# Kernel tuning notes

Measured on AMD Instinct MI355X. Metric: run time of the kernel, lower is better.

Reference implementation:

```python
"""Hybrid parallel-head-group backbone for a diffusion / flow-matching generator over latent tokens.

Four trunk layers. Each layer: adaLN-modulated RMSNorm -> one combined input projection whose columns are
partitioned among three parallel token mixers (windowed GQA with sinks and 2-D axial rotary, bidirectional S5
diagonal complex SSM with GLU, chunked gMLP spatial gating) -> concatenation over head groups -> one output
projection -> gated residual; then adaLN-modulated RMSNorm -> gated ConvFFN (depthwise width-3 conv) -> gated
residual. Context tokens form an un-noised prefix run through the same weights (modulated by c_ctx) that only
read context; latent tokens read context + latent. Final RMSNorm on the latent stream.

Inputs: x (BATCH, SEQ, D_MODEL), c (BATCH, D_MODEL), ctx (BATCH, CTX_LEN, D_MODEL), c_ctx (D_MODEL,),
per-layer weights stacked on a leading DEPTH axis. Output: (BATCH, SEQ, D_MODEL).
"""
import math
import jax
import jax.numpy as jnp
from jax import lax

D_MODEL = 2048
BATCH = 4
SEQ = 4096
DEPTH = 4

CTX_LEN = 256
GRID_W = 64
D_MIX = D_MODEL
ATTN_W = D_MIX // 2
SSM_W = D_MIX // 4
GMLP_W = D_MIX - ATTN_W - SSM_W
HEAD_DIM = 64
N_HEADS = ATTN_W // HEAD_DIM
GQA_RATIO = 8
N_KV_HEADS = N_HEADS // GQA_RATIO
KV_W = N_KV_HEADS * HEAD_DIM
WINDOW = 128
ATTN_BLOCK = 128
ROPE_BASE = 10000.0
SSM_GROUP = 16
SSM_GROUPS = SSM_W // SSM_GROUP
SSM_STATE = 64
DT_MIN = 0.001
DT_MAX = 0.1
GMLP_CHUNK = 128
GMLP_GROUP_W = 128
GMLP_GROUPS = GMLP_W // GMLP_GROUP_W
D_FF = ((8 * D_MODEL // 3 + 255) // 256) * 256
CONV_W = 3
N_MOD = 6
NORM_EPS = 1e-6
OFF_K = ATTN_W
OFF_V = OFF_K + KV_W
OFF_S = OFF_V + KV_W
OFF_GU = OFF_S + SSM_W
OFF_GV = OFF_GU + GMLP_W
N_IN = OFF_GV + GMLP_W


def rms_norm(x, g):
    xf = x.astype(jnp.float32)
    y = xf * lax.rsqrt(jnp.mean(xf * xf, axis=-1, keepdims=True) + NORM_EPS)
    return (y * g.astype(jnp.float32)).astype(x.dtype)


def layer_norm(x, g, b):
    xf = x.astype(jnp.float32)
    mu = jnp.mean(xf, axis=-1, keepdims=True)
    var = jnp.mean(jnp.square(xf - mu), axis=-1, keepdims=True)
    return ((xf - mu) * lax.rsqrt(var + NORM_EPS) * g.astype(jnp.float32) + b.astype(jnp.float32)).astype(x.dtype)


def modulate(h, shift, scale):
    return h * (1 + scale) + shift


def axial_rope_angles(rows):
    row = jnp.repeat(jnp.arange(rows), GRID_W)
    col = jnp.tile(jnp.arange(GRID_W), rows)
    n_freq = HEAD_DIM // 4
    inv_freq = ROPE_BASE ** (-jnp.arange(n_freq, dtype=jnp.float32) / n_freq)
    ang = jnp.stack([row, col], axis=-1).astype(jnp.float32)[:, :, None] * inv_freq
    return jnp.cos(ang), jnp.sin(ang)


def apply_rope(x, cos, sin):
    b, l, h, _ = x.shape
    xr = x.astype(jnp.float32).reshape(b, l, h, 2, 2, HEAD_DIM // 4)
    x1, x2 = xr[..., 0, :], xr[..., 1, :]
    cs, sn = cos[None, :, None], sin[None, :, None]
    out = jnp.stack([x1 * cs - x2 * sn, x1 * sn + x2 * cs], axis=-2)
    return out.reshape(b, l, h, HEAD_DIM).astype(x.dtype)


def window_attention(q, k, v, kc, vc, sink):
    b, l, _, _ = q.shape
    nb = l // ATTN_BLOCK
    n_c = kc.shape[1]
    scale = HEAD_DIM ** -0.5
    qb = q.reshape(b, nb, ATTN_BLOCK, N_KV_HEADS, GQA_RATIO, HEAD_DIM)
    pad = ((0, 0), (ATTN_BLOCK, ATTN_BLOCK), (0, 0), (0, 0))

    def band(t):
        tb = jnp.pad(t, pad).reshape(b, nb + 2, ATTN_BLOCK, N_KV_HEADS, HEAD_DIM)
        return jnp.concatenate([tb[:, :-2], tb[:, 1:-1], tb[:, 2:]], axis=2)

    kw, vw = band(k), band(v)
    s_win = jnp.einsum('bnqkgd,bnjkd->bnkgqj', qb, kw).astype(jnp.float32) * scale
    blk = jnp.arange(nb)[:, None, None]
    qpos = blk * ATTN_BLOCK + jnp.arange(ATTN_BLOCK)[None, :, None]
    kpos = (blk - 1) * ATTN_BLOCK + jnp.arange(3 * ATTN_BLOCK)[None, None, :]
    mask = (jnp.abs(kpos - qpos) <= WINDOW) & (kpos >= 0) & (kpos < l)
    s_win = jnp.where(mask[None, :, None, None], s_win, -jnp.inf)
    s_ctx = jnp.einsum('bnqkgd,bckd->bnkgqc', qb, kc).astype(jnp.float32) * scale
    s_sink = jnp.broadcast_to(sink.astype(jnp.float32).reshape(1, 1, N_KV_HEADS, GQA_RATIO, 1, 1),
                              s_win.shape[:-1] + (1,))
    p = jax.nn.softmax(jnp.concatenate([s_win, s_ctx, s_sink], axis=-1), axis=-1).astype(v.dtype)
    nw = 3 * ATTN_BLOCK
    o = (jnp.einsum('bnkgqj,bnjkd->bnqkgd', p[..., :nw], vw)
         + jnp.einsum('bnkgqc,bckd->bnqkgd', p[..., nw:nw + n_c], vc))
    return o.reshape(b, l, N_HEADS * HEAD_DIM)


def context_attention(qc, kc, vc, sink):
    b, n, _, _ = qc.shape
    qg = qc.reshape(b, n, N_KV_HEADS, GQA_RATIO, HEAD_DIM)
    s = jnp.einsum('bqkgd,bjkd->bkgqj', qg, kc).astype(jnp.float32) * HEAD_DIM ** -0.5
    s_sink = jnp.broadcast_to(sink.astype(jnp.float32).reshape(1, N_KV_HEADS, GQA_RATIO, 1, 1), s.shape[:-1] + (1,))
    p = jax.nn.softmax(jnp.concatenate([s, s_sink], axis=-1), axis=-1).astype(vc.dtype)
    o = jnp.einsum('bkgqj,bjkd->bqkgd', p[..., :n], vc)
    return o.reshape(b, n, N_HEADS * HEAD_DIM)


def s5_discretize(lam_re, lam_im, log_dt, b_re, b_im):
    lam_re = lam_re.astype(jnp.float32)
    lam_im = lam_im.astype(jnp.float32)
    dt = jnp.exp(log_dt.astype(jnp.float32))[:, None]
    mag = jnp.exp(lam_re * dt)
    a_re = mag * jnp.cos(lam_im * dt)
    a_im = mag * jnp.sin(lam_im * dt)
    den = lam_re * lam_re + lam_im * lam_im
    n_re = a_re - 1.0
    f_re = (n_re * lam_re + a_im * lam_im) / den
    f_im = (a_im * lam_re - n_re * lam_im) / den
    b_re = b_re.astype(jnp.float32)
    b_im = b_im.astype(jnp.float32)
    bb_re = f_re[..., None] * b_re - f_im[..., None] * b_im
    bb_im = f_re[..., None] * b_im + f_im[..., None] * b_re
    return a_re, a_im, bb_re, bb_im


def complex_affine_combine(e1, e2):
    a1r, a1i, b1r, b1i = e1
    a2r, a2i, b2r, b2i = e2
    return (a2r * a1r - a2i * a1i, a2r * a1i + a2i * a1r,
            a2r * b1r - a2i * b1i + b2r, a2r * b1i + a2i * b1r + b2i)


def s5_states(u, disc, h0, reverse):
    a_re, a_im, bb_re, bb_im = disc
    bu_re = jnp.einsum('gph,bngh->bngp', bb_re, u)
    bu_im = jnp.einsum('gph,bngh->bngp', bb_im, u)
    if h0 is not None:
        h_re, h_im = h0
        first = -1 if reverse else 0
        bu_re = bu_re.at[:, first].add(a_re * h_re - a_im * h_im)
        bu_im = bu_im.at[:, first].add(a_re * h_im + a_im * h_re)
    shape = bu_re.shape
    elems = (jnp.broadcast_to(a_re, shape), jnp.broadcast_to(a_im, shape), bu_re, bu_im)
    _, _, s_re, s_im = lax.associative_scan(complex_affine_combine, elems, reverse=reverse, axis=1)
    return s_re, s_im


def s5_readout(s_re, s_im, c_re, c_im):
    return jnp.einsum('ghp,bngp->bngh', c_re, s_re) - jnp.einsum('ghp,bngp->bngh', c_im, s_im)


def s5_glu(y, w_glu, b_glu):
    g = jax.nn.gelu(y)
    return g * jax.nn.sigmoid(g @ w_glu + b_glu)


def s5_mixer(u, uc, lam_re, lam_im, log_dt, b_re, b_im, c_re, c_im, d_skip, w_glu, b_glu, ctx_out):
    dtype = u.dtype
    bsz, n, _ = u.shape
    n_c = uc.shape[1]
    u4 = u.astype(jnp.float32).reshape(bsz, n, SSM_GROUPS, SSM_GROUP)
    uc4 = uc.astype(jnp.float32).reshape(bsz, n_c, SSM_GROUPS, SSM_GROUP)
    d4 = d_skip.astype(jnp.float32).reshape(SSM_GROUPS, SSM_GROUP)
    y = d4 * u4
    yc = d4 * uc4 if ctx_out else None
    for direction, rev in enumerate((False, True)):
        disc = s5_discretize(lam_re[direction], lam_im[direction], log_dt[direction], b_re[direction], b_im[direction])
        cr = c_re[direction].astype(jnp.float32)
        ci = c_im[direction].astype(jnp.float32)
        sc_re, sc_im = s5_states(uc4, disc, None, rev)
        end = 0 if rev else -1
        s_re, s_im = s5_states(u4, disc, (sc_re[:, end], sc_im[:, end]), rev)
        y = y + s5_readout(s_re, s_im, cr, ci)
        if ctx_out:
            yc = yc + s5_readout(sc_re, sc_im, cr, ci)
    out = s5_glu(y.reshape(bsz, n, SSM_W).astype(dtype), w_glu, b_glu)
    out_c = s5_glu(yc.reshape(bsz, n_c, SSM_W).astype(dtype), w_glu, b_glu) if ctx_out else None
    return out, out_c


def gmlp_spatial_gate(gu, gv, ln_g, ln_b, w_s, b_s):
    bsz, n, _ = gu.shape
    u = jax.nn.gelu(gu)
    v = layer_norm(jax.nn.gelu(gv), ln_g, ln_b)
    vch = v.reshape(bsz, n // GMLP_CHUNK, GMLP_CHUNK, GMLP_GROUPS, GMLP_GROUP_W)
    mixed = jnp.einsum('gij,bnjgc->bnigc', w_s, vch) + b_s.T[None, None, :, :, None]
    return u * mixed.reshape(bsz, n, GMLP_W)


def conv_ffn(h, w_up, conv_w, conv_b, w_down):
    n = h.shape[1]
    up = h @ w_up
    gate, val = up[..., :D_FF], up[..., D_FF:]
    half = CONV_W // 2
    gp = jnp.pad(gate, ((0, 0), (half, half), (0, 0)))
    gate = sum(gp[:, j:j + n] * conv_w[j] for j in range(CONV_W)) + conv_b
    return (jax.nn.silu(gate) * val) @ w_down


def setup_inputs(seed: int = 0) -> dict:
    key = jax.random.key(seed)
    ks = iter(jax.random.split(key, 40))

    def nrm(shape, std):
        return std * jax.random.normal(next(ks), shape, jnp.float32)

    x = nrm((BATCH, SEQ, D_MODEL), 1.0)
    c = nrm((BATCH, D_MODEL), 1.0)
    ctx = nrm((BATCH, CTX_LEN, D_MODEL), 1.0)
    c_ctx = nrm((D_MODEL,), 1.0)
    w_ada = nrm((DEPTH, D_MODEL, N_MOD * D_MODEL), 0.5 * D_MODEL ** -0.5)
    b_ada = nrm((DEPTH, N_MOD * D_MODEL), 0.02)
    g_mix = 1.0 + nrm((DEPTH, D_MODEL), 0.02)
    g_ffn = 1.0 + nrm((DEPTH, D_MODEL), 0.02)
    w_in = nrm((DEPTH, D_MODEL, N_IN), D_MODEL ** -0.5)
    w_out = nrm((DEPTH, D_MIX, D_MODEL), D_MIX ** -0.5)
    attn_sink = nrm((DEPTH, N_HEADS), 0.5)
    ssm_shape = (DEPTH, 2, SSM_GROUPS, SSM_STATE)
    ssm_lambda_re = -0.5 + nrm(ssm_shape, 0.01)
    ssm_lambda_im = math.pi * jnp.arange(SSM_STATE, dtype=jnp.float32) + nrm(ssm_shape, 0.01)
    ssm_log_dt = jax.random.uniform(next(ks), (DEPTH, 2, SSM_GROUPS), jnp.float32,
                                    minval=math.log(DT_MIN), maxval=math.log(DT_MAX))
    ssm_b_re = nrm((DEPTH, 2, SSM_GROUPS, SSM_STATE, SSM_GROUP), SSM_GROUP ** -0.5)
    ssm_b_im = nrm((DEPTH, 2, SSM_GROUPS, SSM_STATE, SSM_GROUP), SSM_GROUP ** -0.5)
    ssm_c_re = nrm((DEPTH, 2, SSM_GROUPS, SSM_GROUP, SSM_STATE), SSM_STATE ** -0.5)
    ssm_c_im = nrm((DEPTH, 2, SSM_GROUPS, SSM_GROUP, SSM_STATE), SSM_STATE ** -0.5)
    ssm_d = nrm((DEPTH, SSM_W), 1.0)
    ssm_w_glu = nrm((DEPTH, SSM_W, SSM_W), SSM_W ** -0.5)
    ssm_b_glu = nrm((DEPTH, SSM_W), 0.02)
    gmlp_ln_g = 1.0 + nrm((DEPTH, GMLP_W), 0.02)
    gmlp_ln_b = nrm((DEPTH, GMLP_W), 0.02)
    gmlp_w_s = nrm((DEPTH, GMLP_GROUPS, GMLP_CHUNK, GMLP_CHUNK), 0.5 * GMLP_CHUNK ** -0.5)
    gmlp_b_s = 1.0 + nrm((DEPTH, GMLP_GROUPS, GMLP_CHUNK), 0.02)
    ffn_w_up = nrm((DEPTH, D_MODEL, 2 * D_FF), D_MODEL ** -0.5)
    ffn_conv_w = nrm((DEPTH, CONV_W, D_FF), CONV_W ** -0.5)
    ffn_conv_b = nrm((DEPTH, D_FF), 0.02)
    ffn_w_down = nrm((DEPTH, D_FF, D_MODEL), D_FF ** -0.5)
    g_final = 1.0 + nrm((D_MODEL,), 0.02)
    return {'x': x, 'c': c, 'ctx': ctx, 'c_ctx': c_ctx, 'w_ada': w_ada, 'b_ada': b_ada,
            'g_mix': g_mix, 'g_ffn': g_ffn, 'w_in': w_in, 'w_out': w_out, 'attn_sink': attn_sink,
            'ssm_lambda_re': ssm_lambda_re, 'ssm_lambda_im': ssm_lambda_im, 'ssm_log_dt': ssm_log_dt,
            'ssm_b_re': ssm_b_re, 'ssm_b_im': ssm_b_im, 'ssm_c_re': ssm_c_re, 'ssm_c_im': ssm_c_im,
            'ssm_d': ssm_d, 'ssm_w_glu': ssm_w_glu, 'ssm_b_glu': ssm_b_glu,
            'gmlp_ln_g': gmlp_ln_g, 'gmlp_ln_b': gmlp_ln_b, 'gmlp_w_s': gmlp_w_s, 'gmlp_b_s': gmlp_b_s,
            'ffn_w_up': ffn_w_up, 'ffn_conv_w': ffn_conv_w, 'ffn_conv_b': ffn_conv_b, 'ffn_w_down': ffn_w_down,
            'g_final': g_final}


def reference(x, c, ctx, c_ctx, w_ada, b_ada, g_mix, g_ffn, w_in, w_out, attn_sink,
              ssm_lambda_re, ssm_lambda_im, ssm_log_dt, ssm_b_re, ssm_b_im, ssm_c_re, ssm_c_im,
              ssm_d, ssm_w_glu, ssm_b_glu, gmlp_ln_g, gmlp_ln_b, gmlp_w_s, gmlp_b_s,
              ffn_w_up, ffn_conv_w, ffn_conv_b, ffn_w_down, g_final):
    b, l, _ = x.shape
    n_c = ctx.shape[1]
    rows = l // GRID_W
    cos, sin = axial_rope_angles(rows)
    xc = ctx
    act_c = jax.nn.silu(c)
    act_cc = jax.nn.silu(c_ctx)
    for i in range(DEPTH):
        last = i == DEPTH - 1
        mod = (act_c @ w_ada[i] + b_ada[i])[:, None, :]
        mod_c = (act_cc @ w_ada[i] + b_ada[i])[None, None, :]
        shift_a, scale_a, gate_a, shift_f, scale_f, gate_f = jnp.split(mod, N_MOD, axis=-1)
        shift_ac, scale_ac, gate_ac, shift_fc, scale_fc, gate_fc = jnp.split(mod_c, N_MOD, axis=-1)

        h = modulate(rms_norm(x, g_mix[i]), shift_a, scale_a)
        hc = modulate(rms_norm(xc, g_mix[i]), shift_ac, scale_ac)
        z = h @ w_in[i]
        base = OFF_K if last else 0
        zc = hc @ (w_in[i][:, OFF_K:OFF_GU] if last else w_in[i])

        q = apply_rope(z[..., :OFF_K].reshape(b, l, N_HEADS, HEAD_DIM), cos, sin)
        k = apply_rope(z[..., OFF_K:OFF_V].reshape(b, l, N_KV_HEADS, HEAD_DIM), cos, sin)
        v = z[..., OFF_V:OFF_S].reshape(b, l, N_KV_HEADS, HEAD_DIM)
        kc = zc[..., OFF_K - base:OFF_V - base].reshape(b, n_c, N_KV_HEADS, HEAD_DIM)
        vc = zc[..., OFF_V - base:OFF_S - base].reshape(b, n_c, N_KV_HEADS, HEAD_DIM)
        o_attn = window_attention(q, k, v, kc, vc, attn_sink[i])

        o_ssm, o_ssm_c = s5_mixer(z[..., OFF_S:OFF_GU], zc[..., OFF_S - base:OFF_GU - base],
                                  ssm_lambda_re[i], ssm_lambda_im[i], ssm_log_dt[i], ssm_b_re[i], ssm_b_im[i],
                                  ssm_c_re[i], ssm_c_im[i], ssm_d[i], ssm_w_glu[i], ssm_b_glu[i], not last)

        o_gmlp = gmlp_spatial_gate(z[..., OFF_GU:OFF_GV], z[..., OFF_GV:], gmlp_ln_g[i], gmlp_ln_b[i],
                                   gmlp_w_s[i], gmlp_b_s[i])

        x = x + gate_a * (jnp.concatenate([o_attn, o_ssm, o_gmlp], axis=-1) @ w_out[i])
        x = x + gate_f * conv_ffn(modulate(rms_norm(x, g_ffn[i]), shift_f, scale_f),
                                  ffn_w_up[i], ffn_conv_w[i], ffn_conv_b[i], ffn_w_down[i])

        if not last:
            qc = zc[..., :OFF_K].reshape(b, n_c, N_HEADS, HEAD_DIM)
            o_attn_c = context_attention(qc, kc, vc, attn_sink[i])
            o_gmlp_c = gmlp_spatial_gate(zc[..., OFF_GU:OFF_GV], zc[..., OFF_GV:], gmlp_ln_g[i], gmlp_ln_b[i],
                                         gmlp_w_s[i], gmlp_b_s[i])
            xc = xc + gate_ac * (jnp.concatenate([o_attn_c, o_ssm_c, o_gmlp_c], axis=-1) @ w_out[i])
            xc = xc + gate_fc * conv_ffn(modulate(rms_norm(xc, g_ffn[i]), shift_fc, scale_fc),
                                         ffn_w_up[i], ffn_conv_w[i], ffn_conv_b[i], ffn_w_down[i])
    return rms_norm(x, g_final)
```

## Files before the change

kernel.hip:

```cpp
#include <hip/hip_runtime.h>
#include <cstdio>
#include <cstdint>
namespace pg8 {
#define PG8_LAS __attribute__((address_space(3)))
typedef unsigned short bf16_t;
typedef short bf16x8 __attribute__((ext_vector_type(8)));
typedef float f32x4 __attribute__((ext_vector_type(4)));
typedef unsigned u32x4 __attribute__((ext_vector_type(4)));
constexpr int BM = 256, BK = 64, HALF = 128, HTB = HALF * BK * 2  , STAGE_BYTES = 8 * HTB, NXCD = 8, WGM = 4;

__host__ __device__ __forceinline__ int lds_byte(int r, int c) { const int st = (r >> 4) * 2 + (c >> 5), rr = r & 15, cc = c & 31, ob = rr * 64 + cc * 2; return st * 1024 + (ob ^ (((ob >> 9) & 1) << 5)); }
__host__ __device__ __forceinline__ void stage_rc(int b, int& R, int& C) { const int st = b / 1024, sb = b % 1024, swz = sb ^ (((sb >> 9) & 1) << 5); R = (st >> 1) * 16 + swz / 64; C = (st & 1) * 32 + (swz % 64) / 2; }
__host__ __device__ __forceinline__ int perm32(int rho) { const int n = rho >> 4, i = rho & 15; return 8 * (i >> 2) + 4 * n + (i & 3); }

struct Unit { int pm, pn, kb, nt, aux; };
struct Gemm { const bf16_t* A; const bf16_t* Bt; int M, N, K, ld; };

struct StaticOrder {
    int nM, nN, nwg, G, c;
    __host__ __device__ void init(int M, int N, int G_, int c_) { nM = M / BM; nN = N / BM; nwg = nM * nN; G = G_; c = c_; }
    __host__ __device__ bool next(int i, Unit& u) const {
        const long L = (long)i * G + c; if (L >= nwg) return false;
        int wgid = (int)L; { const int q = nwg / NXCD, r = nwg % NXCD, xcd = wgid % NXCD, off = wgid / NXCD; wgid = (xcd < r ? xcd * (q + 1) : r * (q + 1) + (xcd - r) * q) + off; }
        const int nig = WGM * nN, gid = wgid / nig, fm = gid * WGM, gsz = (nM - fm) < WGM ? (nM - fm) : WGM;
        u.pm = fm + ((wgid % nig) % gsz); u.pn = (wgid % nig) / gsz; u.kb = 0; u.nt = 0; u.aux = 0; return true;
    }
    __device__ __forceinline__ void a_ready(const Unit&) const {}
    __device__ __forceinline__ void done(const Unit&) const {}
};

__device__ __forceinline__ unsigned cvt_pk_bf16(float lo, float hi) { unsigned r; asm volatile("v_cvt_pk_bf16_f32 %0, %1, %2" : "=v"(r) : "v"(lo), "v"(hi)); return r; }
typedef float f32x2 __attribute__((ext_vector_type(2)));
template <int ACT  > struct EpiBf16 {
    static constexpr bool PERM = true, AFTER_DRAIN = false, PERM_A = false; static_assert(ACT == 0 || ACT == 1, "EpiBf16: ACT is 0 (none) or 1 (gelu_pk)");
    bf16_t* O; int ldc; const float* bias; int split_cols; size_t split_stride; float scale0;
    __device__ __forceinline__ void operator()(const f32x4 (&acc)[2][2][4][2], const Unit& u, int wr, int wc, int fr, int fq) const {
        const int row0 = u.pm * BM + wr * 64 + fr; int colt = u.pn * BM; bf16_t* base = O;
        float sc = 1.f; if (split_cols) { const int t = colt / split_cols; base += (size_t)t * split_stride; colt -= t * split_cols; if (t == 0) sc = scale0; }
        const int col0 = colt + wc * 32 + 8 * fq, bcol0 = u.pn * BM + wc * 32 + 8 * fq;
        f32x4 bv[2][2];
#pragma unroll
        for (int bj = 0; bj < 2; ++bj)
#pragma unroll
            for (int n = 0; n < 2; ++n) bv[bj][n] = bias ? *(const f32x4*)(bias + bcol0 + bj * HALF + 4 * n) : (f32x4){0.f, 0.f, 0.f, 0.f};
#pragma unroll
        for (int ai = 0; ai < 2; ++ai)
#pragma unroll
            for (int m = 0; m < 4; ++m) { bf16_t* rowp = base + (size_t)(row0 + ai * HALF + m * 16) * ldc + col0;
#pragma unroll
                for (int bj = 0; bj < 2; ++bj) { f32x4 v0 = acc[ai][bj][m][0] + bv[bj][0], v1 = acc[ai][bj][m][1] + bv[bj][1];
                                        v0 = v0 * sc; v1 = v1 * sc; u32x4 w; w.x = cvt_pk_bf16(v0[0], v0[1]); w.y = cvt_pk_bf16(v0[2], v0[3]); w.z = cvt_pk_bf16(v1[0], v1[1]); w.w = cvt_pk_bf16(v1[2], v1[3]);
                    *(u32x4*)(rowp + bj * HALF) = w; } }
    }
};
template <class Epi, class Sched, bool ALIGN_EPI = false, bool SP2 = false>
__device__ __forceinline__ void gemm_phase(PG8_LAS unsigned char* lds, const Gemm g, const Sched& S, const Epi& E, const int wave_id) {
    int tid_; asm volatile("v_mbcnt_lo_u32_b32 %0, -1, 0\n\tv_mbcnt_hi_u32_b32 %0, -1, %0" : "=v"(tid_)); tid_ += wave_id * 64;
    const int tid = tid_, wid = __builtin_amdgcn_readfirstlane(tid >> 6), lane = tid & 63, wr = wid >> 2, wc = wid & 3, fr = lane & 15, fq = lane >> 4;
    const int K = g.ld, nt0 = g.K / BK;
    unsigned voffA[2], voffB[2];
#pragma unroll
    for (int i = 0; i < 2; ++i) { int R, C; stage_rc(tid * 16 + i * 8192, R, C); const int Rb = Epi::PERM ? ((R & ~31) + perm32(R & 31)) : R;
        const int Ra = Epi::PERM_A ? ((R & ~63) + 4 * (R & 15) + ((R >> 4) & 3)) : R;
        voffA[i] = (unsigned)(Ra * K + C) * 2u; voffB[i] = (unsigned)(Rb * K + C) * 2u; }
    const size_t kstep = (size_t)(BK * 2);
    const size_t hstep = (size_t)HALF * K * 2;
    const size_t tstep = 2 * hstep;
    const unsigned ldsw = (unsigned)wid * 1024u;
    const int aoff = lds_byte(wr * 64 + fr, fq * 8), boff = lds_byte(wc * 32 + fr, fq * 8);
#define PG8_SA(b, h) (((b) * 2 + (h)) * HTB)
#define PG8_SB(b, h) ((4 + (b) * 2 + (h)) * HTB)
#define PG8_STAGE(bufoff, gbase, voff) do { _Pragma("unroll") for (int _i = 0; _i < 2; ++_i) \
        __builtin_amdgcn_global_load_lds((const unsigned*)((const char*)(gbase) + (voff)[_i]), (PG8_LAS unsigned*)(lds + (bufoff) + ldsw + _i * 8192), 16, 0, 0); } while (0)
#define PG8_LDA(dst, b, h) do { _Pragma("unroll") for (int m = 0; m < 4; ++m) _Pragma("unroll") for (int k = 0; k < 2; ++k) dst[m][k] = *(const PG8_LAS bf16x8*)(lds + PG8_SA(b, h) + aoff + m * 2048 + k * 1024); } while (0)
#define PG8_LDB(dst, b, h) do { _Pragma("unroll") for (int n = 0; n < 2; ++n) _Pragma("unroll") for (int k = 0; k < 2; ++k) dst[n][k] = *(const PG8_LAS bf16x8*)(lds + PG8_SB(b, h) + boff + n * 2048 + k * 1024); } while (0)
#define PG8_MMA(ai, bj, At, Bt) do { __builtin_amdgcn_s_setprio(1); _Pragma("unroll") for (int m = 0; m < 4; ++m) _Pragma("unroll") for (int n = 0; n < 2; ++n) _Pragma("unroll") for (int k = 0; k < 2; ++k) \
        acc[ai][bj][m][n] = __builtin_amdgcn_mfma_f32_16x16x32_bf16(Bt[n][k], At[m][k], acc[ai][bj][m][n], 0, 0, 0); __builtin_amdgcn_s_setprio(0); } while (0)
#define PG8_WAIT_V(n) asm volatile("s_waitcnt vmcnt(" #n ")" ::: "memory")
#define PG8_WAIT_L(n) asm volatile("s_waitcnt lgkmcnt(" #n ")" ::: "memory")
#define PG8_BAR __builtin_amdgcn_s_barrier()
#define PG8_SCHED __builtin_amdgcn_sched_barrier(0)
    Unit cur, nxt; int ui = 0;
    if (!S.next(0, cur)) return;
    f32x4 acc[2][2][4][2];
#pragma unroll
    for (int a = 0; a < 2; ++a)
#pragma unroll
        for (int b = 0; b < 2; ++b)
#pragma unroll
            for (int m = 0; m < 4; ++m)
#pragma unroll
                for (int n = 0; n < 2; ++n) acc[a][b][m][n] = (f32x4){0.f, 0.f, 0.f, 0.f};
    bf16x8 At[4][2], B0[2][2], B1[2][2];
    const char* cA = (const char*)g.A + (size_t)cur.pm * tstep + cur.kb; const char* cB = (const char*)g.Bt + (size_t)cur.pn * tstep + cur.kb;
    S.a_ready(cur);
    if constexpr (SP2) {
        PG8_STAGE(PG8_SB(0, 0), cB, voffB); PG8_STAGE(PG8_SB(0, 1), cB + hstep, voffB); PG8_STAGE(PG8_SA(0, 0), cA, voffA); PG8_STAGE(PG8_SA(0, 1), cA + hstep, voffA);
        if (wr == 1) PG8_BAR;
        PG8_WAIT_V(2); PG8_BAR;
        PG8_STAGE(PG8_SB(1, 0), cB + kstep, voffB); PG8_STAGE(PG8_SA(1, 0), cA + kstep, voffA); PG8_STAGE(PG8_SB(1, 1), cB + hstep + kstep, voffB);
        PG8_WAIT_V(6); PG8_BAR;
    } else {
        PG8_STAGE(PG8_SB(0, 0), cB, voffB); PG8_STAGE(PG8_SA(0, 0), cA, voffA); PG8_STAGE(PG8_SB(0, 1), cB + hstep, voffB); PG8_STAGE(PG8_SA(0, 1), cA + hstep, voffA);
        if (wr == 1) PG8_BAR;
        PG8_WAIT_V(4); PG8_BAR;
        PG8_STAGE(PG8_SB(1, 0), cB + kstep, voffB); PG8_STAGE(PG8_SA(1, 0), cA + kstep, voffA); PG8_STAGE(PG8_SB(1, 1), cB + hstep + kstep, voffB);
        PG8_WAIT_V(6); PG8_BAR;
    }
    for (;;) {
        const bool has_next = S.next(ui + 1, nxt); const int nt = cur.nt ? cur.nt : nt0;
        const char* nA = has_next ? (const char*)g.A + (size_t)nxt.pm * tstep + nxt.kb : cA; const char* nB = has_next ? (const char*)g.Bt + (size_t)nxt.pn * tstep + nxt.kb : cB;
        for (int t = 0; t < nt; t += 2) {
            const bool last = (t == nt - 2);
            const char* a1 = cA + (size_t)(t + 1) * kstep;
            const char* a2 = last ? nA : cA + (size_t)(t + 2) * kstep; const char* b2 = last ? nB : cB + (size_t)(t + 2) * kstep;
            const char* a3 = a2 + kstep; const char* b3 = b2 + kstep;
            if (last && has_next) S.a_ready(nxt);
            if constexpr (SP2) {
            PG8_LDB(B0, 0, 0); PG8_LDB(B1, 0, 1); PG8_SCHED; PG8_LDA(At, 0, 0); PG8_STAGE(PG8_SA(1, 1), a1 + hstep, voffA);
            PG8_WAIT_V(8); PG8_WAIT_L(0); PG8_BAR; PG8_MMA(0, 0, At, B0); PG8_MMA(0, 1, At, B1); PG8_BAR; PG8_SCHED;
            PG8_LDA(At, 0, 1); PG8_STAGE(PG8_SB(0, 0), b2, voffB); PG8_STAGE(PG8_SB(0, 1), b2 + hstep, voffB); PG8_STAGE(PG8_SA(0, 0), a2, voffA);
            PG8_WAIT_V(8); PG8_WAIT_L(0); PG8_BAR; PG8_MMA(1, 0, At, B0); PG8_MMA(1, 1, At, B1); PG8_BAR; PG8_SCHED;
            PG8_LDB(B0, 1, 0); PG8_LDB(B1, 1, 1); PG8_SCHED; PG8_LDA(At, 1, 0); PG8_STAGE(PG8_SA(0, 1), a2 + hstep, voffA);
            PG8_WAIT_V(8); PG8_WAIT_L(0); PG8_BAR; PG8_MMA(0, 0, At, B0); PG8_MMA(0, 1, At, B1); PG8_BAR; PG8_SCHED;
            PG8_LDA(At, 1, 1); PG8_STAGE(PG8_SB(1, 0), b3, voffB); PG8_STAGE(PG8_SB(1, 1), b3 + hstep, voffB); PG8_STAGE(PG8_SA(1, 0), a3, voffA);
            PG8_WAIT_V(8); PG8_WAIT_L(0); PG8_BAR; PG8_MMA(1, 0, At, B0); PG8_MMA(1, 1, At, B1); PG8_BAR; PG8_SCHED;
            } else {
            PG8_LDB(B0, 0, 0); PG8_SCHED; PG8_LDA(At, 0, 0); PG8_STAGE(PG8_SA(1, 1), a1 + hstep, voffA);
            PG8_WAIT_L(8); PG8_BAR; PG8_WAIT_L(0); PG8_MMA(0, 0, At, B0); PG8_BAR; PG8_SCHED;
            PG8_LDB(B1, 0, 1); PG8_STAGE(PG8_SB(0, 0), b2, voffB);
            PG8_BAR; PG8_WAIT_L(0); PG8_MMA(0, 1, At, B1); PG8_BAR;
            PG8_LDA(At, 0, 1); PG8_STAGE(PG8_SA(0, 0), a2, voffA);
            PG8_BAR; PG8_WAIT_L(0); PG8_MMA(1, 0, At, B0); PG8_BAR; PG8_SCHED;
            PG8_STAGE(PG8_SB(0, 1), b2 + hstep, voffB);
            PG8_WAIT_V(6); PG8_BAR; PG8_MMA(1, 1, At, B1); PG8_BAR;
            PG8_LDB(B0, 1, 0); PG8_SCHED; PG8_LDA(At, 1, 0); PG8_STAGE(PG8_SA(0, 1), a2 + hstep, voffA);
            PG8_WAIT_L(8); PG8_BAR; PG8_WAIT_L(0); PG8_MMA(0, 0, At, B0); PG8_BAR; PG8_SCHED;
            PG8_LDB(B1, 1, 1); PG8_STAGE(PG8_SB(1, 0), b3, voffB);
            PG8_BAR; PG8_WAIT_L(0); PG8_MMA(0, 1, At, B1); PG8_BAR;
            PG8_LDA(At, 1, 1); PG8_STAGE(PG8_SA(1, 0), a3, voffA);
            PG8_BAR; PG8_WAIT_L(0); PG8_MMA(1, 0, At, B0); PG8_BAR; PG8_SCHED;
            PG8_STAGE(PG8_SB(1, 1), b3 + hstep, voffB);
            PG8_WAIT_V(6); PG8_BAR; PG8_MMA(1, 1, At, B1); PG8_BAR;
            }
        }
        if constexpr (ALIGN_EPI) { if (wr == 0) PG8_BAR; }
        if constexpr (!Epi::AFTER_DRAIN) { E(acc, cur, wr, wc, fr, fq); S.done(cur); }
        if (!has_next) break;
#pragma unroll
        for (int a = 0; a < 2; ++a)
#pragma unroll
            for (int b = 0; b < 2; ++b)
#pragma unroll
                for (int m = 0; m < 4; ++m)
#pragma unroll
                    for (int n = 0; n < 2; ++n) acc[a][b][m][n] = (f32x4){0.f, 0.f, 0.f, 0.f};
        cur = nxt; cA = nA; cB = nB; ++ui;
        if constexpr (ALIGN_EPI) { if (wr == 1) PG8_BAR; }
    }
    PG8_WAIT_V(0);
    if constexpr (!ALIGN_EPI) { if (wr == 0) PG8_BAR; }
    PG8_BAR;
    if constexpr (Epi::AFTER_DRAIN) { E.fused(acc, cur, wr, wc, fr, fq, lds, wid, lane); S.done(cur); }
#undef PG8_SA
#undef PG8_SB
#undef PG8_STAGE
#undef PG8_LDA
#undef PG8_LDB
#undef PG8_MMA
#undef PG8_WAIT_V
#undef PG8_WAIT_L
#undef PG8_BAR
#undef PG8_SCHED
}
}

#ifndef PG8_SP2
#define PG8_SP2 true
#endif

constexpr int DM = 2048, NB = 4, SEQ = 4096, DEPTH = 4, CTXL = 256;
constexpr int ML = NB * SEQ, MC = NB * CTXL, MA = ML + MC;
constexpr int OFF_K = 1024, OFF_V = 1152, OFF_S = 1280, OFF_GU = 1792, OFF_GV = 2304, N_IN = 2816;
constexpr int SSM_W = 512, GMLP_W = 512, DFF = 5632, NUP = 2 * DFF, NMOD = 6 * DM, NSH = N_IN + NUP;
constexpr float NORM_EPS = 1e-6f;

constexpr size_t MiB = 1u << 20;
constexpr size_t WS_CTL = 0, CTL_ZERO_BYTES = 1 * MiB;
constexpr size_t WS_MOD = 1 * MiB;
constexpr size_t WS_SA = 2 * MiB;
constexpr size_t WS_SBBR = 3 * MiB, WS_SBBI = 4 * MiB;
constexpr size_t WS_ROPE = 5 * MiB;
constexpr size_t WS_GSV = 6 * MiB;
constexpr size_t WS_SHW = 7 * MiB;
constexpr size_t WS_SHWP = 9 * MiB;
constexpr size_t WS_SSQ = 44 * MiB;
constexpr size_t WS_APOW = 49 * MiB;
constexpr size_t WS_KL = 52 * MiB;
constexpr size_t WS_PT = 54 * MiB;
constexpr size_t WS_ET = 70 * MiB;
constexpr size_t WS_CS = 86 * MiB;
constexpr size_t WS_CY = 120 * MiB;
constexpr size_t WS_WSB = 137 * MiB;
constexpr size_t WS_W = 138 * MiB;
constexpr size_t W_IN_B = (size_t)N_IN * DM * 2, W_OUT_B = (size_t)DM * DM * 2, W_UP_B = (size_t)NUP * DM * 2, W_DN_B = (size_t)DM * DFF * 2, W_GLU_B = (size_t)SSM_W * SSM_W * 2;
constexpr size_t W_LAYER_B = W_IN_B + W_OUT_B + W_UP_B + W_DN_B + W_GLU_B;
constexpr size_t WS_XS = WS_W + ((DEPTH * W_LAYER_B + MiB - 1) / MiB) * MiB;
constexpr size_t WS_A = WS_XS + (size_t)MA * DM * 4;
constexpr size_t WS_Z = WS_A + (size_t)MA * DM * 2;
constexpr size_t WS_CAT = WS_Z + (size_t)MA * N_IN * 2;
constexpr size_t WS_GS = WS_CAT + (size_t)MA * DM * 2;
constexpr size_t WS_ACT = WS_GS + (size_t)MA * 512 * 2;
constexpr size_t WS_EG = WS_ACT + (size_t)MA * DFF * 2;
constexpr size_t WS_EV = WS_EG + (size_t)68 * 44 * 4 * 128 * 4;
constexpr size_t WS_SLAB = WS_EV + (size_t)68 * 44 * 2 * 128 * 4;
constexpr size_t WS_RSTD = WS_SLAB + (size_t)8 * MC * DM * 4;
constexpr size_t WS_END2 = WS_RSTD + (size_t)2 * MA * 4;
static_assert(WS_SHW + (size_t)DEPTH * 5 * NSH * 4 <= WS_SHWP && WS_SHWP + (size_t)32 * DEPTH * 5 * NSH * 4 <= WS_SSQ && WS_SSQ + (size_t)2 * MA * 32 * 4 <= WS_APOW, "d_ws map");
constexpr int CW_BAR = 4096;

constexpr int RING_OFF = 0, RING_BYTES = 131072;
constexpr int RT_OFF = 131072, EDG_OFF = RT_OFF + 1024;
constexpr int RT_OFF_UNUSED = 0;
constexpr int LDSCTL_OFF = 135168, MISC_OFF = LDSCTL_OFF + 320;
constexpr int ROPE_OFF = 136192, ROPE_STRIDE = 36;
constexpr int LDS_BYTES = 154624;
constexpr int NWAVES = 8;

#define GAS __attribute__((address_space(1)))
#define LAS __attribute__((address_space(3)))
typedef unsigned short bf16;
typedef unsigned v4u __attribute__((ext_vector_type(4)));
typedef unsigned v2u __attribute__((ext_vector_type(2)));
typedef float f32x4 __attribute__((ext_vector_type(4)));
typedef float f32x2 __attribute__((ext_vector_type(2)));
#define RLX_AGENT __ATOMIC_RELAXED, __HIP_MEMORY_SCOPE_AGENT
#define LDS_WAIT() asm volatile("s_waitcnt lgkmcnt(0)" ::: "memory")
#define VM_WAIT() asm volatile("s_waitcnt vmcnt(0)" ::: "memory")
#define WG_BAR() asm volatile("s_waitcnt lgkmcnt(0)\n\ts_barrier" ::: "memory")
typedef float f32x2_cv __attribute__((ext_vector_type(2))); typedef __bf16 bf16x2_cv __attribute__((ext_vector_type(2)));
__device__ __forceinline__ unsigned pk2(float lo, float hi) { f32x2_cv v = {lo, hi}; bf16x2_cv b = __builtin_convertvector(v, bf16x2_cv); return __builtin_bit_cast(unsigned, b); }
__device__ __forceinline__ unsigned f2bf(float f) { return pk2(f, 0.f) & 0xffffu; }
__device__ __forceinline__ float bflo(unsigned w) { return __uint_as_float(w << 16); }
__device__ __forceinline__ float bfhi(unsigned w) { return __uint_as_float(w & 0xffff0000u); }
__device__ __forceinline__ float bf2f(bf16 h) { return __uint_as_float((unsigned)h << 16); }
__device__ __forceinline__ float fexp(float x) { return __builtin_amdgcn_exp2f(x * 1.4426950408889634f); }
__device__ __forceinline__ float frcp(float x) { return __builtin_amdgcn_rcpf(x); }
__device__ __forceinline__ float gelu_tanh(float x) { const float u = 0.7978845608028654f * (x + 0.044715f * x * x * x); const float e = fexp(2.f * u); return x - x * frcp(e + 1.f); }
__device__ __forceinline__ float sigmoidf(float x) { return frcp(1.f + fexp(-x)); }
__device__ __forceinline__ float wave_sum(float v) {
    v += __int_as_float(__builtin_amdgcn_mov_dpp(__float_as_int(v), 0xB1, 0xf, 0xf, false));
    v += __int_as_float(__builtin_amdgcn_mov_dpp(__float_as_int(v), 0x4E, 0xf, 0xf, false));
    v += __int_as_float(__builtin_amdgcn_mov_dpp(__float_as_int(v), 0x141, 0xf, 0xf, false));
    v += __int_as_float(__builtin_amdgcn_mov_dpp(__float_as_int(v), 0x140, 0xf, 0xf, false));
    { auto r = __builtin_amdgcn_permlane16_swap(__float_as_uint(v), __float_as_uint(v), false, false); v = __uint_as_float(r[0]) + __uint_as_float(r[1]); }
    { auto r = __builtin_amdgcn_permlane32_swap(__float_as_uint(v), __float_as_uint(v), false, false); v = __uint_as_float(r[0]) + __uint_as_float(r[1]); }
    return v;
}

#define XB_TMO      128
#define XB_XCNT(j)  (256  + 64 * (j))
#define XB_XSUB(j)  (1280 + 64 * (j))
#define XB_XGEN(j)  (2304 + 64 * (j))
#define XB_TOP      3328
#define XB_TOPGEN   3392
#define XCD_BAR_WORDS 3456
#define XB_SPIN_CAP (1u << 18)

__device__ __forceinline__ unsigned xb_ld(unsigned* p)              { return __hip_atomic_load(p, __ATOMIC_RELAXED, __HIP_MEMORY_SCOPE_AGENT); }
__device__ __forceinline__ unsigned xb_add(unsigned* p, unsigned v) { return __hip_atomic_fetch_add(p, v, __ATOMIC_RELAXED, __HIP_MEMORY_SCOPE_AGENT); }
__device__ __forceinline__ unsigned xb_xcc_id() { return (unsigned)__builtin_amdgcn_s_getreg((3 << 11) | 20) & 0xFu; }
#define XB_SPIN(cond, bar) do { unsigned _sp = 0; while (cond) { __builtin_amdgcn_s_sleep(1); \
    if ((++_sp & 255u) == 0u) { if (xb_ld(&(bar)[XB_TMO])) break; if (_sp > XB_SPIN_CAP) { atomicAdd(&(bar)[XB_TMO], 1u); break; } } } } while (0)

struct XcdBarrier {
    unsigned* bar; unsigned x;
    volatile LAS unsigned* st;
};

__device__ __forceinline__ XcdBarrier xcd_barrier_post(unsigned* bar, volatile LAS unsigned* st) {
    XcdBarrier b; b.bar = bar; b.x = xb_xcc_id(); b.st = st;
    if (threadIdx.x == 0) (void)xb_add(&bar[XB_XCNT(b.x)], 1u);
    return b;
}
__device__ __forceinline__ void xcd_barrier_complete(unsigned* bar, unsigned x, unsigned& nloc, unsigned& nx) {
    const unsigned G = gridDim.x * gridDim.y * gridDim.z;
    unsigned sum, cnt, mine, sp = 0u;
    for (;;) {
        sum = 0u; cnt = 0u; mine = 0u;
#pragma unroll
        for (unsigned j = 0; j < 16; ++j) { const unsigned c = xb_ld(&bar[XB_XCNT(j)]); sum += c; cnt += (c > 0u) ? 1u : 0u; mine = (j == x) ? c : mine; }
        if (sum == G) break;
        __builtin_amdgcn_s_sleep(1);
        if ((++sp & 255u) == 0u) { if (xb_ld(&bar[XB_TMO])) break; if (sp > XB_SPIN_CAP) { atomicAdd(&bar[XB_TMO], 1u); break; } }
    }
    nloc = mine > 0u ? mine : 1u; nx = cnt > 0u ? cnt : 1u;
}

__device__ __forceinline__ void xcd_barrier(const XcdBarrier& b) {
    asm volatile("s_waitcnt vmcnt(0)" ::: "memory");
    __syncthreads();
    if (threadIdx.x == 0) {
        unsigned* bar = b.bar;
        __builtin_amdgcn_s_waitcnt(0);
        unsigned nloc = b.st[0], nx = b.st[1];
        if (nloc == 0u) { xcd_barrier_complete(bar, b.x, nloc, nx); b.st[0] = nloc; b.st[1] = nx; }
        const unsigned old = xb_add(&bar[XB_XSUB(b.x)], 1u);
        const unsigned gen = old / nloc;
        if (old + 1u == (gen + 1u) * nloc) {
            __builtin_amdgcn_fence(__ATOMIC_RELEASE, "agent");
            asm volatile("s_waitcnt vmcnt(0)" ::: "memory");
            const unsigned og = xb_add(&bar[XB_TOP], 1u);
            const unsigned tg = og / nx;
            if (og + 1u == (tg + 1u) * nx) xb_add(&bar[XB_TOPGEN], 1u);
            else XB_SPIN(xb_ld(&bar[XB_TOPGEN]) == tg, bar);
            __builtin_amdgcn_fence(__ATOMIC_ACQUIRE, "agent");
            xb_add(&bar[XB_XGEN(b.x)], 1u);
            asm volatile("s_waitcnt vmcnt(0)" ::: "memory");
        } else {
            XB_SPIN(xb_ld(&bar[XB_XGEN(b.x)]) == gen, bar);
            __builtin_amdgcn_fence(__ATOMIC_ACQUIRE, "agent");
            asm volatile("s_waitcnt vmcnt(0)" ::: "memory");
        }
    }
    __syncthreads();
}


enum { I_X = 0, I_C, I_CTX, I_CCTX, I_WADA, I_BADA, I_GMIX, I_GFFN, I_WIN, I_WOUT, I_SINK, I_LRE, I_LIM, I_LDT, I_BRE, I_BIM, I_CRE, I_CIM, I_SD, I_WGLU, I_BGLU,
       I_LNG, I_LNB, I_WS, I_BS, I_WUP, I_CW, I_CB, I_WDN, I_GFIN, N_INPUTS };
struct Args { const float* in[N_INPUTS]; float* out; unsigned char* ws; int ph_lo, ph_hi; };
static_assert(sizeof(Args) == N_INPUTS * 8 + 8 + 8 + 8, "Args has no padding");
struct Frame { LAS unsigned char* lds; int tid, lane, wave, G, bid, gw, NGW, gws, gt, NGT; };

__device__ __forceinline__ bf16* w_in_t(unsigned char* ws, int l) { return (bf16*)(ws + WS_W + (size_t)l * W_LAYER_B); }
__device__ __forceinline__ bf16* w_out_t(unsigned char* ws, int l) { return (bf16*)(ws + WS_W + (size_t)l * W_LAYER_B + W_IN_B); }
__device__ __forceinline__ bf16* w_up_t(unsigned char* ws, int l) { return (bf16*)(ws + WS_W + (size_t)l * W_LAYER_B + W_IN_B + W_OUT_B); }
__device__ __forceinline__ bf16* w_dn_t(unsigned char* ws, int l) { return (bf16*)(ws + WS_W + (size_t)l * W_LAYER_B + W_IN_B + W_OUT_B + W_UP_B); }
__device__ __forceinline__ bf16* w_glu_t(unsigned char* ws, int l) { return (bf16*)(ws + WS_W + (size_t)l * W_LAYER_B + W_IN_B + W_OUT_B + W_UP_B + W_DN_B); }
__device__ __forceinline__ int mod_row(int r) { return r < ML ? (r >> 12) : 4; }

struct TrItem { const float* W; bf16* WT; const float* sh; float* shp; int K, N, item, upperm; };
__device__ __forceinline__ void tr_load(const TrItem& d, int lane, float (&v)[32]) {
    const int nblk = d.N / 32, kb = d.item / nblk, nb = d.item % nblk, k0 = 64 * kb, n0 = 32 * nb;
#pragma unroll
    for (int i = 0; i < 32; ++i) v[i] = d.W[(size_t)(k0 + 2 * i + (lane >> 5)) * d.N + n0 + (lane & 31)];
}
__device__ __forceinline__ void tr_finish(const TrItem& d, LAS float* scr, int lane, const float (&v)[32]) {
    const int K = d.K, nblk = d.N / 32, kb = d.item / nblk, nb = d.item % nblk, k0 = 64 * kb, n0 = 32 * nb;
    const int n0o = !d.upperm ? n0 : (n0 < DFF ? 256 * (n0 >> 7) + (n0 & 127) : 256 * ((n0 - DFF) >> 7) + 128 + ((n0 - DFF) & 127));
#pragma unroll
    for (int i = 0; i < 32; ++i) scr[(2 * i + (lane >> 5)) * 33 + (lane & 31)] = v[i];
    if (d.sh) {
#pragma unroll
        for (int m = 0; m < 5; ++m) scr[64 * 33 + m * 64 + lane] = d.sh[(size_t)m * NMOD + k0 + lane]; }
    LDS_WAIT(); asm volatile("" ::: "memory");
    const int c = lane & 7;
#pragma unroll
    for (int j = 0; j < 4; ++j) { const int n = (lane >> 3) + 8 * j; const LAS float* s = scr + (8 * c) * 33 + n;
        v4u o; o.x = pk2(s[0 * 33], s[1 * 33]); o.y = pk2(s[2 * 33], s[3 * 33]); o.z = pk2(s[4 * 33], s[5 * 33]); o.w = pk2(s[6 * 33], s[7 * 33]);
        *(GAS v4u*)(d.WT + (size_t)(n0o + n) * K + k0 + 8 * c) = o; }
    if (d.sh) { const int n = lane & 31, hf = lane >> 5; float p[5] = {0.f, 0.f, 0.f, 0.f, 0.f};
#pragma unroll
        for (int i = 0; i < 32; ++i) { const float wv = scr[(32 * hf + i) * 33 + n];
#pragma unroll
            for (int m = 0; m < 5; ++m) p[m] += scr[64 * 33 + m * 64 + 32 * hf + i] * wv; }
#pragma unroll
        for (int m = 0; m < 5; ++m) { p[m] += __shfl_xor(p[m], 32); if (lane < 32) d.shp[(size_t)m * NSH + n0o + n] = p[m]; } }
    LDS_WAIT(); asm volatile("" ::: "memory");
}
__device__ __forceinline__ TrItem tr_decode_a(const Args& a, int it) {
    constexpr int I_OUT = (DM / 64) * (DM / 32), I_DN = (DFF / 64) * (DM / 32), I_GLU = (SSM_W / 64) * (SSM_W / 32), I_LA = I_OUT + I_DN + I_GLU;
    const int l = it / I_LA; int r = it % I_LA; unsigned char* ws = a.ws;
    if (r < I_OUT) return TrItem{a.in[I_WOUT] + (size_t)l * DM * DM, w_out_t(ws, l), nullptr, nullptr, DM, DM, r, 0}; r -= I_OUT;
    if (r < I_DN) return TrItem{a.in[I_WDN] + (size_t)l * DFF * DM, w_dn_t(ws, l), nullptr, nullptr, DFF, DM, r, 0}; r -= I_DN;
    return TrItem{a.in[I_WGLU] + (size_t)l * SSM_W * SSM_W, w_glu_t(ws, l), nullptr, nullptr, SSM_W, SSM_W, r, 0};
}
__device__ __forceinline__ TrItem tr_decode_b(const Args& a, int it) {
    constexpr int I_IN = (DM / 64) * (N_IN / 32), I_UP = (DM / 64) * (NUP / 32), I_LB = I_IN + I_UP;
    const int l = it / I_LB; int r = it % I_LB; unsigned char* ws = a.ws; const float* modl = (const float*)(ws + WS_MOD) + (size_t)l * 5 * NMOD; float* SHWP = (float*)(ws + WS_SHWP);
    if (r < I_IN) { const int kb = r / (N_IN / 32); return TrItem{a.in[I_WIN] + (size_t)l * DM * N_IN, w_in_t(ws, l), modl, SHWP + (size_t)(kb * DEPTH + l) * 5 * NSH, DM, N_IN, r, 0}; } r -= I_IN;
    const int kb = r / (NUP / 32); return TrItem{a.in[I_WUP] + (size_t)l * DM * NUP, w_up_t(ws, l), modl + 3 * DM, SHWP + (size_t)(kb * DEPTH + l) * 5 * NSH + N_IN, DM, NUP, r, 1};
}
template <bool LIST_B> __device__ __forceinline__ void tr_run(const Frame& F, const Args& a, LAS float* scr, int nitems) {
#pragma unroll 1
    for (int it = F.gw; it < nitems; it += 2 * F.NGW) {
        const int itb = it + F.NGW; const bool hb = itb < nitems; float v0[32], v1[32];
        tr_load(LIST_B ? tr_decode_b(a, it) : tr_decode_a(a, it), F.lane, v0);
        if (hb) tr_load(LIST_B ? tr_decode_b(a, itb) : tr_decode_a(a, itb), F.lane, v1);
        tr_finish(LIST_B ? tr_decode_b(a, it) : tr_decode_a(a, it), scr, F.lane, v0);
        if (hb) tr_finish(LIST_B ? tr_decode_b(a, itb) : tr_decode_a(a, itb), scr, F.lane, v1);
    }
}
__device__ __forceinline__ void p0a_conv(const Frame& F, const Args& a) {
    { constexpr int I_LA = (DM / 64) * (DM / 32) + (DFF / 64) * (DM / 32) + (SSM_W / 64) * (SSM_W / 32);
      tr_run<false>(F, a, (LAS float*)(F.lds + RING_OFF + 65536 + F.wave * 8704), DEPTH * I_LA); }
}
__device__ __forceinline__ void p0a(const Frame& F, const Args& a) {
    unsigned char* ws = a.ws;
    { LAS float* SC = (LAS float*)(F.lds); LAS f32x4* PP = (LAS f32x4*)(F.lds + 40960); float* MOD = (float*)(ws + WS_MOD);
      const float* cc = a.in[I_C]; const float* cx = a.in[I_CCTX]; const float* wada = a.in[I_WADA]; const float* bada = a.in[I_BADA];
      for (int i = F.tid; i < 5 * DM; i += NWAVES * 64) { const int m = i >> 11, k = i & (DM - 1); const float c = m < 4 ? cc[m * DM + k] : cx[k]; SC[i] = c * sigmoidf(c); }
      WG_BAR();
#pragma unroll 1
      for (int it = F.bid; it < DEPTH * 64; it += F.G) { const int l = it >> 6, nb = it & 63, k0 = 256 * F.wave;
          const int ln = F.lane < 48 ? F.lane : 47;
          const f32x4* w = (const f32x4*)(wada + ((size_t)l * DM + k0) * NMOD + nb * 192) + ln; f32x4 acc[5];
#pragma unroll
          for (int m = 0; m < 5; ++m) acc[m] = (f32x4){0.f, 0.f, 0.f, 0.f};
#pragma unroll 32
          for (int kk = 0; kk < 256; ++kk) { const f32x4 wv = __builtin_nontemporal_load(w + (size_t)kk * (NMOD / 4));
#pragma unroll
              for (int m = 0; m < 5; ++m) acc[m] = acc[m] + wv * SC[m * DM + k0 + kk]; }
#pragma unroll
          for (int m = 0; m < 5; ++m) PP[(F.wave * 5 + m) * 64 + F.lane] = acc[m];
          WG_BAR();
          if (F.tid < 320 && (F.tid & 63) < 48) { const int m = F.tid >> 6, nn = F.tid & 63; f32x4 s = *(const f32x4*)(bada + l * NMOD + nb * 192 + 4 * nn);
#pragma unroll
              for (int w8 = 0; w8 < 8; ++w8) s = s + PP[(w8 * 5 + m) * 64 + nn];
              *(f32x4*)(MOD + (size_t)(l * 5 + m) * NMOD + nb * 192 + 4 * nn) = s; }
          WG_BAR();
      } }
    { float* SA = (float*)(ws + WS_SA); float* SBR = (float*)(ws + WS_SBBR); float* SBI = (float*)(ws + WS_SBBI); float* APW = (float*)(ws + WS_APOW);
      for (int it = F.gt; it < DEPTH * 2 * 32 * 64 * 18; it += F.NGT) { const int i = it / 18, k = it % 18;
          const double lr = a.in[I_LRE][i], li = a.in[I_LIM][i], dt = exp((double)a.in[I_LDT][i >> 6]);
          if (k < 17) { const double mk = exp(lr * dt * k), an = li * dt * k; APW[(size_t)i * 34 + 2 * k] = (float)(mk * cos(an)); APW[(size_t)i * 34 + 2 * k + 1] = (float)(mk * sin(an)); }
          else { const double mag = exp(lr * dt), ar = mag * cos(li * dt), ai = mag * sin(li * dt); const double den = lr * lr + li * li, nr = ar - 1.0;
              const double fr = (nr * lr + ai * li) / den, fi = (ai * lr - nr * li) / den;
              SA[2 * i] = (float)ar; SA[2 * i + 1] = (float)ai;
#pragma unroll 4
              for (int h = 0; h < 16; ++h) { const double br = a.in[I_BRE][(size_t)i * 16 + h], bi = a.in[I_BIM][(size_t)i * 16 + h];
                  SBR[(size_t)i * 16 + h] = (float)(fr * br - fi * bi); SBI[(size_t)i * 16 + h] = (float)(fr * bi + fi * br); } }
      } }
    { const float* wsf = a.in[I_WS]; bf16* WSB = (bf16*)(ws + WS_WSB); for (int i = F.gt; i < DEPTH * 4 * 128 * 128; i += F.NGT) WSB[i] = (bf16)f2bf(wsf[i]); }
    { float* RC = (float*)(ws + WS_ROPE); float* RS = RC + SEQ * 32;
      for (int i = F.gt; i < SEQ * 32; i += F.NGT) { const int t = i >> 5, j = i & 31, ax = j >> 4, f = j & 15;
          const float inv = powf(10000.f, -(float)f / 16.f); const float ang = (float)(ax == 0 ? (t >> 6) : (t & 63)) * inv;
          RC[i] = cosf(ang); RS[i] = sinf(ang); } }
}

__device__ __forceinline__ void p0b_conv(const Frame& F, const Args& a) {
    unsigned char* ws = a.ws; const float* MOD = (const float*)(ws + WS_MOD); float* SHWP = (float*)(ws + WS_SHWP);
    { constexpr int I_LB = (DM / 64) * (N_IN / 32) + (DM / 64) * (NUP / 32);
      tr_run<true>(F, a, (LAS float*)(F.lds + RING_OFF + F.wave * 16384), DEPTH * I_LB); }
}
__device__ __forceinline__ void p0b(const Frame& F, const Args& a) {
    unsigned char* ws = a.ws; const float* MOD = (const float*)(ws + WS_MOD);
    { float* GSV = (float*)(ws + WS_GSV);
      for (int i = F.gt; i < DEPTH * 2 * 5 * DM; i += F.NGT) { const int k = i & (DM - 1), m = (i >> 11) % 5, w = (i / (5 * DM)) & 1, l = i / (10 * DM);
          GSV[i] = (w ? a.in[I_GFFN][l * DM + k] : a.in[I_GMIX][l * DM + k]) * (1.f + MOD[(size_t)(l * 5 + m) * NMOD + (w ? 4 : 1) * DM + k]); } }
    { bf16* A = (bf16*)(ws + WS_A);
      for (int r = F.gw; r < MA; r += F.NGW) {
          const float* xrow = r < ML ? a.in[I_X] + (size_t)r * DM : a.in[I_CTX] + (size_t)(r - ML) * DM;
          const f32x4* xr = (const f32x4*)xrow + F.lane; const float* gm = a.in[I_GMIX]; const float* sc = MOD + (size_t)mod_row(r) * NMOD + DM; v2u* o = (v2u*)(A + (size_t)r * DM) + F.lane; float s = 0.f;
          f32x4 v[8], gg[8];
#pragma unroll
          for (int j = 0; j < 8; ++j) { v[j] = xr[64 * j]; gg[j] = *(const f32x4*)(gm + 4 * F.lane + 256 * j) * (*(const f32x4*)(sc + 4 * F.lane + 256 * j) + 1.f); }
#pragma unroll
          for (int j = 0; j < 8; ++j) { s += (v[j].x * v[j].x + v[j].y * v[j].y) + (v[j].z * v[j].z + v[j].w * v[j].w); const f32x4 y = v[j] * gg[j]; v2u w; w.x = pk2(y.x, y.y); w.y = pk2(y.z, y.w); o[64 * j] = w; }
          s = wave_sum(s); if (F.lane == 0) ((float*)(ws + WS_RSTD))[r] = __builtin_amdgcn_rsqf(s * (1.f / DM) + NORM_EPS);
      } }
}
__device__ __forceinline__ void p0c(const Frame& F, const Args& a) {
    unsigned char* ws = a.ws;
    { const float* SHWP = (const float*)(ws + WS_SHWP); float* SHW = (float*)(ws + WS_SHW);
      for (int i = F.gt; i < DEPTH * 5 * NSH; i += F.NGT) { float s = 0.f;
#pragma unroll 8
          for (int kb = 0; kb < 32; ++kb) s += SHWP[(size_t)kb * DEPTH * 5 * NSH + i];
          SHW[i] = s; } }

}

__device__ __forceinline__ void conv_fixup(const Frame& F, const Args& a, int l) {
    const float* EG = (const float*)(a.ws + WS_EG); const float* EV = (const float*)(a.ws + WS_EV); bf16* ACT = (bf16*)(a.ws + WS_ACT); const float* cw = a.in[I_CW] + (size_t)l * 3 * DFF; const float* cb = a.in[I_CB] + (size_t)l * DFF;
    for (int idx = F.gt; idx < 60 * 2 * DFF; idx += F.NGT) { const int c = idx % DFF, wh = (idx / DFF) & 1, bi = idx / (2 * DFF); const int pm = 16 * (bi / 15) + (bi % 15), pn = c >> 7, cc = c & 127;
        const float* ep = EG + ((size_t)(pm * 44 + pn) * 4) * 128 + cc; const float* en = EG + ((size_t)((pm + 1) * 44 + pn) * 4) * 128 + cc;
        float gm, g0, gp, vv;
        if (wh == 0) { gm = ep[2 * 128]; g0 = ep[3 * 128]; gp = en[0]; vv = EV[((size_t)(pm * 44 + pn) * 2 + 1) * 128 + cc]; }
        else { gm = ep[3 * 128]; g0 = en[0]; gp = en[128]; vv = EV[((size_t)((pm + 1) * 44 + pn) * 2) * 128 + cc]; }
        const float pre = cw[c] * gm + cw[DFF + c] * g0 + cw[2 * DFF + c] * gp + cb[c];
        ACT[(size_t)(256 * (pm + 1) - 1 + wh) * DFF + c] = (bf16)f2bf(pre * sigmoidf(pre) * vv); }
}
__device__ __forceinline__ void lat_rstd(const Frame& F, const Args& a, int stage) {
    const float* SSQ = (const float*)(a.ws + WS_SSQ) + (stage == 0 ? (size_t)MA * 32 : 0); float* RST = (float*)(a.ws + WS_RSTD) + (stage == 0 ? MA : 0);
    for (int r = F.gt; r < ML; r += F.NGT) { const f32x4* p = (const f32x4*)(SSQ + (size_t)r * 32); f32x4 s = p[0];
#pragma unroll
        for (int j = 1; j < 8; ++j) s = s + p[j];
        RST[r] = __builtin_amdgcn_rsqf(((s.x + s.y) + (s.z + s.w)) * (1.f / DM) + NORM_EPS); }
}
__device__ __forceinline__ void ctx_reduce(const Frame& F, const Args& a, int l, int stage) {
    const float* SL = (const float*)(a.ws + WS_SLAB); float* XS = (float*)(a.ws + WS_XS); bf16* A = (bf16*)(a.ws + WS_A); const int nks = 8;
    const float* gate = (const float*)(a.ws + WS_MOD) + (size_t)(l * 5 + 4) * NMOD + (stage == 0 ? 2 : 5) * DM;
    const float* gsn = (const float*)(a.ws + WS_GSV) + (size_t)((stage == 0 ? l * 2 + 1 : (l + 1) * 2) * 5 + 4) * DM;
    float* RST = (float*)(a.ws + WS_RSTD) + (stage == 0 ? MA : 0);
    for (int r = F.gw; r < MC; r += F.NGW) { const size_t row = (size_t)ML + r;
        const float* xr = (l == 0 && stage == 0) ? a.in[I_CTX] + (size_t)r * DM : XS + row * DM; float s = 0.f;
        f32x4 pp[8], xx[8];
#pragma unroll
        for (int j = 0; j < 8; ++j) { const int k = 4 * F.lane + 256 * j; pp[j] = *(const f32x4*)(SL + (size_t)r * DM + k); xx[j] = *(const f32x4*)(xr + k);
            for (int ks = 1; ks < nks; ++ks) pp[j] = pp[j] + *(const f32x4*)(SL + ((size_t)ks * MC + r) * DM + k); }
#pragma unroll
        for (int j = 0; j < 8; ++j) { const int k = 4 * F.lane + 256 * j; const f32x4 p = pp[j];
            const f32x4 x = xx[j] + *(const f32x4*)(gate + k) * p; *(f32x4*)(XS + row * DM + k) = x; s += (x.x * x.x + x.y * x.y) + (x.z * x.z + x.w * x.w);
            const f32x4 y = x * *(const f32x4*)(gsn + k); v2u w; w.x = pk2(y.x, y.y); w.y = pk2(y.z, y.w); *(v2u*)(A + row * DM + k) = w; }
        s = wave_sum(s); if (F.lane == 0) RST[row] = __builtin_amdgcn_rsqf(s * (1.f / DM) + NORM_EPS);
    }
}
__device__ __forceinline__ void final_norm(const Frame& F, const Args& a) {
    const float* XS = (const float*)(a.ws + WS_XS); const float* g = a.in[I_GFIN];
    f32x4 gg[8];
#pragma unroll
    for (int j = 0; j < 8; ++j) gg[j] = *(const f32x4*)(g + 4 * F.lane + 256 * j);
#pragma unroll 1
    for (int r = F.gw; r < ML; r += 2 * F.NGW) {
        const int r1 = r + F.NGW < ML ? r + F.NGW : r; f32x4 v0[8], v1[8]; float s0 = 0.f, s1 = 0.f;
        const f32x4* x0 = (const f32x4*)(XS + (size_t)r * DM) + F.lane; const f32x4* x1 = (const f32x4*)(XS + (size_t)r1 * DM) + F.lane;
#pragma unroll
        for (int j = 0; j < 8; ++j) { v0[j] = x0[64 * j]; v1[j] = x1[64 * j]; }
#pragma unroll
        for (int j = 0; j < 8; ++j) { s0 += (v0[j].x * v0[j].x + v0[j].y * v0[j].y) + (v0[j].z * v0[j].z + v0[j].w * v0[j].w); s1 += (v1[j].x * v1[j].x + v1[j].y * v1[j].y) + (v1[j].z * v1[j].z + v1[j].w * v1[j].w); }
        const float rs0 = __builtin_amdgcn_rsqf(wave_sum(s0) * (1.f / DM) + NORM_EPS), rs1 = __builtin_amdgcn_rsqf(wave_sum(s1) * (1.f / DM) + NORM_EPS);
        f32x4* o0 = (f32x4*)(a.out + (size_t)r * DM) + F.lane; f32x4* o1 = (f32x4*)(a.out + (size_t)r1 * DM) + F.lane;
#pragma unroll
        for (int j = 0; j < 8; ++j) { o0[64 * j] = v0[j] * rs0 * gg[j]; o1[64 * j] = v1[j] * rs1 * gg[j]; }
    }
}
namespace att {
typedef short bf16x8 __attribute__((ext_vector_type(8)));
typedef short s16x4 __attribute__((ext_vector_type(4)));
typedef float f32x16 __attribute__((ext_vector_type(16)));
typedef unsigned u32x4 __attribute__((ext_vector_type(4)));
constexpr int SLOTB = 8192, LDS_K = 0, LDS_V = 3 * SLOTB, LDS_WS = 6 * SLOTB, LDS_OST = LDS_WS + 8 * 64 * 4, LDS_TOTAL = LDS_OST + 8 * 4096;
constexpr float C2 = 0.125f * 1.4426950408889634f, LOG2E = 1.4426950408889634f;
__device__ __forceinline__ int crow(int r, int hi) { return (r & 3) + 8 * (r >> 2) + 4 * hi; }
__device__ __forceinline__ void glds16(const void* gsrc, unsigned lds_dst) { unsigned keep;
    asm volatile("s_mov_b32 %0, m0\n\ts_mov_b32 m0, %2\n\ts_nop 0\n\tglobal_load_lds_dwordx4 %1, off\n\ts_mov_b32 m0, %0" : "=&s"(keep) : "v"(gsrc), "s"(lds_dst) : "memory"); }
typedef float f32x2_t __attribute__((ext_vector_type(2))); typedef __bf16 bf16x2_t __attribute__((ext_vector_type(2)));
__device__ __forceinline__ unsigned cvtpk_s(float lo, float hi) { f32x2_t v = {lo, hi}; bf16x2_t b = __builtin_convertvector(v, bf16x2_t); return __builtin_bit_cast(unsigned, b); }
#define ATT_SBAR() __builtin_amdgcn_sched_barrier(0)
__device__ __forceinline__ void pv2(f32x16 (&o)[2][2], int vb, const bf16x8 (&pa)[2][4]) {
#pragma unroll
    for (int d0 = 0; d0 < 2; ++d0) { s16x4 lo[4], hi[4];
#pragma unroll
        for (int ks = 0; ks < 4; ++ks) {
            asm volatile("ds_read_b64_tr_b16 %0,%1 offset:%c2" : "=&v"(lo[ks]) : "v"(vb), "i"(d0 * 4096 + ks * 1024) : "memory");
            asm volatile("ds_read_b64_tr_b16 %0,%1 offset:%c2" : "=&v"(hi[ks]) : "v"(vb), "i"(d0 * 4096 + ks * 1024 + 512) : "memory"); }
        asm volatile("s_waitcnt lgkmcnt(0)" ::: "memory"); ATT_SBAR();
#pragma unroll
        for (int ks = 0; ks < 4; ++ks) { const bf16x8 vf = (bf16x8){lo[ks][0], lo[ks][1], lo[ks][2], lo[ks][3], hi[ks][0], hi[ks][1], hi[ks][2], hi[ks][3]};
            o[0][d0] = __builtin_amdgcn_mfma_f32_32x32x16_bf16(pa[0][ks], vf, o[0][d0], 0, 0, 0);
            o[1][d0] = __builtin_amdgcn_mfma_f32_32x32x16_bf16(pa[1][ks], vf, o[1][d0], 0, 0, 0); }
    }
}
__device__ __forceinline__ void unit(LAS unsigned char* shm, const bf16* Z, bf16* CAT, float sinkv, int qrow0, int qpos0, int krow_ctx, int krow_lat, int kh, bool latent, int wid, int lane) {
    constexpr float THR = 8.f;
    const int r32 = lane & 31, hi = lane >> 5; const int head = kh * 8 + wid;
    const unsigned lds0 = (unsigned)(uintptr_t)shm;
    LAS float* wsf = (LAS float*)(shm + LDS_WS) + wid * 64;
    bf16x8 qr[2][4];
    int jlo = 0, nband = 0;
    if (latent) { const int j = qpos0 >> 6; jlo = j - 2 < 0 ? 0 : j - 2; const int jhi = j + 2 > 63 ? 63 : j + 2; nband = jhi - jlo + 1; }
    const int NT = 4 + nband;
    const size_t koff = (size_t)lane * N_IN + OFF_K + kh * 64 + wid * 8;
    const size_t voff = (size_t)(16 * (wid & 3) + (lane >> 2)) * N_IN + OFF_V + kh * 64 + (wid >> 2) * 32 + (lane & 3) * 8;
    const unsigned kdst = lds0 + LDS_K + wid * 1024, vdst = lds0 + LDS_V + wid * 1024;
#define ATT_TROW(t) ((t) < 4 ? krow_ctx + 64 * (t) : krow_lat + 64 * (jlo + (t) - 4))
#define ATT_DMA(t, slot) do { const int tr_ = ATT_TROW(t); glds16(Z + (size_t)tr_ * N_IN + koff, (unsigned)__builtin_amdgcn_readfirstlane(kdst + (slot))); glds16(Z + (size_t)tr_ * N_IN + voff, (unsigned)__builtin_amdgcn_readfirstlane(vdst + (slot))); } while (0)
    const int vb0 = (int)(lds0 + LDS_V) + ((lane >> 4) & 1) * 32 + (lane & 3) * 8 + (4 * hi + ((lane & 15) >> 2)) * 64;
    float m[2] = {0.f, 0.f}, l[2] = {0.f, 0.f}; f32x16 o[2][2]; o[0][0] = f32x16{}; o[0][1] = f32x16{}; o[1][0] = f32x16{}; o[1][1] = f32x16{};
    f32x16 negm[2]; negm[0] = f32x16{}; negm[1] = f32x16{};
    ATT_DMA(0, 0);
#pragma unroll
    for (int x = 0; x < 2; ++x) { const bf16* Qw = Z + (size_t)(qrow0 + 32 * x + r32) * N_IN + head * 64 + hi * 8;
#pragma unroll
        for (int d0 = 0; d0 < 4; ++d0) qr[x][d0] = *(const bf16x8*)(Qw + d0 * 16); }
    asm volatile("s_waitcnt vmcnt(0)" ::: "memory");
    ATT_DMA(1, SLOTB);
    int slot = 0, slot2 = 2 * SLOTB;
#pragma unroll 1
    for (int t = 0; t < NT; ++t) {
        if (t + 1 < NT) { asm volatile("s_waitcnt vmcnt(2)\n\ts_barrier" ::: "memory"); } else { asm volatile("s_waitcnt vmcnt(0)\n\ts_barrier" ::: "memory"); }
        if (t + 2 < NT) ATT_DMA(t + 2, slot2);
        f32x16 p[2][2]; p[0][0] = negm[0]; p[0][1] = negm[0]; p[1][0] = negm[1]; p[1][1] = negm[1];
        { const LAS unsigned char* kb = shm + LDS_K + slot + hi * 1024 + r32 * 16;
#pragma unroll
          for (int d0 = 0; d0 < 4; ++d0) { const bf16x8 b0 = *(const LAS bf16x8*)(kb + d0 * 2048), b1 = *(const LAS bf16x8*)(kb + d0 * 2048 + 512);
#pragma unroll
              for (int x = 0; x < 2; ++x) { p[x][0] = __builtin_amdgcn_mfma_f32_32x32x16_bf16(b0, qr[x][d0], p[x][0], 0, 0, 0); p[x][1] = __builtin_amdgcn_mfma_f32_32x32x16_bf16(b1, qr[x][d0], p[x][1], 0, 0, 0); } } }
        bf16x8 pa[2][4];
#pragma unroll
        for (int x = 0; x < 2; ++x) {
            if (t >= 4) { const int kp0 = 64 * (jlo + t - 4), qx0 = qpos0 + 32 * x;
                if (kp0 + 63 - qx0 > 128 || qx0 + 31 - kp0 > 128) {
#pragma unroll
                    for (int r = 0; r < 16; ++r) { const int d = kp0 + crow(r, hi) - (qx0 + r32); if (d > 128 || d < -128) p[x][0][r] = -INFINITY; if (d + 32 > 128 || d + 32 < -128) p[x][1][r] = -INFINITY; } } }
            float mx = __builtin_fmaxf(__builtin_fmaxf(p[x][0][0], p[x][1][0]), __builtin_fmaxf(p[x][0][1], p[x][1][1]));
#pragma unroll
            for (int r = 2; r < 16; r += 2) mx = __builtin_fmaxf(__builtin_fmaxf(mx, __builtin_fmaxf(p[x][0][r], p[x][1][r])), __builtin_fmaxf(p[x][0][r + 1], p[x][1][r + 1]));
            { auto rr = __builtin_amdgcn_permlane32_swap(__float_as_uint(mx), __float_as_uint(mx), false, false); mx = __builtin_fmaxf(__uint_as_float(rr[0]), __uint_as_float(rr[1])); }
            if (__any(t == 0 || mx > THR)) {
                const float d = t == 0 ? mx : __builtin_fmaxf(mx, 0.f), f = t == 0 ? 0.f : __builtin_amdgcn_exp2f(-d); m[x] += d; l[x] *= f;
#pragma unroll
                for (int r = 0; r < 16; ++r) { p[x][0][r] -= d; p[x][1][r] -= d; negm[x][r] = -m[x]; }
                if (t > 0) { if (hi == 0) wsf[r32] = f;
#pragma unroll
                    for (int r = 0; r < 16; ++r) { const float g = wsf[crow(r, hi)]; o[x][0][r] *= g; o[x][1][r] *= g; } } }
            float rs = 0.f;
#pragma unroll
            for (int r = 0; r < 16; ++r) { p[x][0][r] = __builtin_amdgcn_exp2f(p[x][0][r]); p[x][1][r] = __builtin_amdgcn_exp2f(p[x][1][r]); rs += p[x][0][r] + p[x][1][r]; }
            l[x] += rs;
#pragma unroll
            for (int k = 0; k < 4; ++k) { const int h2 = k >> 1, b8 = (k & 1) * 8;
                const u32x4 w = (u32x4){cvtpk_s(p[x][h2][b8 + 0], p[x][h2][b8 + 1]), cvtpk_s(p[x][h2][b8 + 2], p[x][h2][b8 + 3]), cvtpk_s(p[x][h2][b8 + 4], p[x][h2][b8 + 5]), cvtpk_s(p[x][h2][b8 + 6], p[x][h2][b8 + 7])};
                pa[x][k] = __builtin_bit_cast(bf16x8, w); }
        }
        pv2(o, vb0 + slot, pa);
        asm volatile("s_waitcnt lgkmcnt(0)" ::: "memory");
        { const int s_ = slot; slot = slot == 2 * SLOTB ? 0 : slot + SLOTB; slot2 = s_; }
    }
#undef ATT_DMA
#undef ATT_TROW
#pragma unroll
    for (int x = 0; x < 2; ++x) { float lx = l[x];
        { auto rr = __builtin_amdgcn_permlane32_swap(__float_as_uint(lx), __float_as_uint(lx), false, false); lx = __uint_as_float(rr[0]) + __uint_as_float(rr[1]); }
        lx += __builtin_amdgcn_exp2f(sinkv * LOG2E - m[x]);
        if (hi == 0) wsf[32 + r32] = lx;
        asm volatile("s_waitcnt lgkmcnt(0)" ::: "memory");
        float rli[16];
#pragma unroll
        for (int r = 0; r < 16; ++r) rli[r] = __builtin_amdgcn_rcpf(wsf[32 + crow(r, hi)]);
        bf16* Ow = CAT + (size_t)(qrow0 + 32 * x) * DM + head * 64;
        LAS bf16* stg = (LAS bf16*)(shm + LDS_OST) + wid * 2048;
#pragma unroll
        for (int r = 0; r < 16; ++r) { const int orow = crow(r, hi);
#pragma unroll
            for (int d0 = 0; d0 < 2; ++d0) stg[orow * 64 + d0 * 32 + r32] = (bf16)f2bf(o[x][d0][r] * rli[r]); }
        asm volatile("s_waitcnt lgkmcnt(0)" ::: "memory");
#pragma unroll
        for (int i = 0; i < 4; ++i) { const int row = i * 8 + (lane >> 3), ch = lane & 7; const u32x4 v = *(const LAS u32x4*)(stg + row * 64 + ch * 8); *(u32x4*)(Ow + (size_t)row * DM + ch * 8) = v; }
        asm volatile("s_waitcnt lgkmcnt(0)" ::: "memory"); }
    asm volatile("s_waitcnt lgkmcnt(0)\n\ts_barrier" ::: "memory");
}
#undef ATT_SBAR
}
__device__ __forceinline__ void attn_phase(const Frame& F, const Args& a, int l, bool with_ctx) {
    const bf16* Z = (const bf16*)(a.ws + WS_Z); bf16* CAT = (bf16*)(a.ws + WS_CAT); const float* sink = a.in[I_SINK] + l * 16;
    const int v = (F.G % 8 == 0) ? (F.bid % 8) * (F.G / 8) + F.bid / 8 : F.bid;
    const int NU = 512 + (with_ctx ? 32 : 0);
#pragma unroll 1
    for (int ui = v; ui < NU; ui += F.G) {
        const bool lat = ui < 512; const int uc = ui - 512;
        const int b = lat ? ui >> 7 : uc >> 3, kh = lat ? (ui >> 6) & 1 : (uc >> 2) & 1, qb = lat ? ui & 63 : uc & 3;
        att::unit(F.lds + RING_OFF, Z, CAT, sink[kh * 8 + F.wave], (lat ? b * SEQ : ML + b * CTXL) + qb * 64, lat ? qb * 64 : 0, ML + b * CTXL, b * SEQ, kh, lat, F.wave, F.lane);
    }
}

typedef short bf16x8_t __attribute__((ext_vector_type(8)));
__device__ __forceinline__ void s5_tables(const Frame& F, const Args& a) {
    unsigned char* ws = a.ws; const float* AP = (const float*)(ws + WS_APOW); const float* SBR = (const float*)(ws + WS_SBBR); const float* SBI = (const float*)(ws + WS_SBBI);
    const float* cre = a.in[I_CRE]; const float* cim = a.in[I_CIM];
    bf16* KL = (bf16*)(ws + WS_KL); bf16* PT = (bf16*)(ws + WS_PT); bf16* ET = (bf16*)(ws + WS_ET);
    LAS float* L = (LAS float*)(F.lds + RING_OFF);
    constexpr int DS = 6272;
    WG_BAR();
#pragma unroll 1
    for (int lg = F.bid; lg < DEPTH * 32; lg += F.G) { const int l = lg >> 5, g = lg & 31;
        for (int i = F.tid; i < 2 * DS; i += NWAVES * 64) { const int d = i / DS, r = i % DS; const int i0 = ((l * 2 + d) * 32 + g) * 64; float v;
            if (r < 2176) v = AP[(size_t)i0 * 34 + r]; else if (r < 3200) v = SBR[(size_t)i0 * 16 + r - 2176]; else if (r < 4224) v = SBI[(size_t)i0 * 16 + r - 3200];
            else if (r < 5248) v = cre[(size_t)(i0 >> 6) * 1024 + r - 4224]; else v = cim[(size_t)(i0 >> 6) * 1024 + r - 5248];
            L[i] = v; }
        WG_BAR();
        { const int d = F.tid >> 8, k = (F.tid >> 4) & 15, h = F.tid & 15; const LAS float* D = L + d * DS; float acc[16];
#pragma unroll
          for (int hp = 0; hp < 16; ++hp) acc[hp] = 0.f;
#pragma unroll 4
          for (int p = 0; p < 64; ++p) { const float pr = D[p * 34 + 2 * k], pi = D[p * 34 + 2 * k + 1], cr = D[4224 + h * 64 + p], ci = D[5248 + h * 64 + p]; const float wr = cr * pr - ci * pi, wi = cr * pi + ci * pr;
#pragma unroll
              for (int q4 = 0; q4 < 4; ++q4) { const f32x4 br = *(const LAS f32x4*)(D + 2176 + p * 16 + 4 * q4), bi = *(const LAS f32x4*)(D + 3200 + p * 16 + 4 * q4);
#pragma unroll
                  for (int e = 0; e < 4; ++e) acc[4 * q4 + e] += wr * br[e] - wi * bi[e]; } }
          if (k == 0 && d == 1) {
#pragma unroll
              for (int hp = 0; hp < 16; ++hp) L[2 * DS + h * 16 + hp] = acc[hp]; }
          WG_BAR();
          if (k == 0 && d == 0) { const float dsk = a.in[I_SD][l * SSM_W + g * 16 + h];
#pragma unroll
              for (int hp = 0; hp < 16; ++hp) acc[hp] += L[2 * DS + h * 16 + hp] + (hp == h ? dsk : 0.f); }
          if (!(k == 0 && d == 1)) { const int li = d == 0 ? 15 + k : 15 - k; v4u w0, w1;
              w0.x = pk2(acc[0], acc[1]); w0.y = pk2(acc[2], acc[3]); w0.z = pk2(acc[4], acc[5]); w0.w = pk2(acc[6], acc[7]); w1.x = pk2(acc[8], acc[9]); w1.y = pk2(acc[10], acc[11]); w1.z = pk2(acc[12], acc[13]); w1.w = pk2(acc[14], acc[15]);
              v4u* o = (v4u*)(KL + (((size_t)lg * 31 + li) * 16 + h) * 16); o[0] = w0; o[1] = w1; } }
#pragma unroll 1
        for (int e8 = F.tid; e8 < 8192; e8 += NWAVES * 64) { unsigned pw[4], ew[4];
#pragma unroll
            for (int j = 0; j < 4; ++j) { float pv[2], ev[2];
#pragma unroll
                for (int u = 0; u < 2; ++u) { const int idx = e8 * 8 + 2 * j + u;
                    { const int kk = idx & 255, tp = kk >> 4, hp = kk & 15, s = idx >> 8, d = s >> 7, p = (s >> 1) & 63, ri = s & 1; const LAS float* D = L + d * DS; const int k = d ? tp : 15 - tp;
                      const float pr = D[p * 34 + 2 * k], pi = D[p * 34 + 2 * k + 1], br = D[2176 + p * 16 + hp], bi = D[3200 + p * 16 + hp]; pv[u] = ri ? pr * bi + pi * br : pr * br - pi * bi; }
                    { const int s = idx & 255, d = s >> 7, p = (s >> 1) & 63, ri = s & 1, th = idx >> 8, t = th >> 4, h = th & 15; const LAS float* D = L + d * DS; const int k = d ? 16 - t : t + 1;
                      const float pr = D[p * 34 + 2 * k], pi = D[p * 34 + 2 * k + 1], cr = D[4224 + h * 64 + p], ci = D[5248 + h * 64 + p]; ev[u] = ri ? -(cr * pi + ci * pr) : cr * pr - ci * pi; } }
                pw[j] = pk2(pv[0], pv[1]); ew[j] = pk2(ev[0], ev[1]); }
            *(v4u*)(PT + (size_t)lg * 65536 + e8 * 8) = (v4u){pw[0], pw[1], pw[2], pw[3]}; *(v4u*)(ET + (size_t)lg * 65536 + e8 * 8) = (v4u){ew[0], ew[1], ew[2], ew[3]}; }
        WG_BAR();
    }
}
__device__ __forceinline__ void s5_stage_u(const Frame& F, const bf16* Z, int g, int c0, int nc, LAS unsigned char* dst) {
    v4u w[8];
#pragma unroll
    for (int j = 0; j < 8; ++j) { const int p0 = F.tid + j * NWAVES * 64, p = p0 < nc * 32 ? p0 : nc * 32 - 1; const int r = p >> 1, hf = p & 1; w[j] = *(const v4u*)(Z + (size_t)(c0 * 16 + r) * N_IN + OFF_S + g * 16 + hf * 8); }
#pragma unroll
    for (int j = 0; j < 8; ++j) { const int p = F.tid + j * NWAVES * 64; if (p < nc * 32) { const int r = p >> 1, hf = p & 1; *(LAS v4u*)(dst + (r >> 4) * 528 + (r & 15) * 32 + hf * 16) = w[j]; } }
}
__device__ __forceinline__ void s5_chunk_states(const Frame& F, const Args& a, int l) {
    const bf16* Z = (const bf16*)(a.ws + WS_Z); const bf16* PT = (const bf16*)(a.ws + WS_PT); float* CS = (float*)(a.ws + WS_CS);
    const int n16 = F.lane & 15, kq = F.lane >> 4; LAS unsigned char* UL = F.lds + RING_OFF;
#pragma unroll 1
    for (int it = F.bid; it < 384; it += F.G) {
        const bool lat = it < 256; const int g = it & 31, c0 = lat ? 128 * (it >> 5) : 1024 + 16 * ((it - 256) >> 5), nct = lat ? 8 : 1; const int lg = l * 32 + g;
        s5_stage_u(F, Z, g, c0, nct * 16, UL); asm volatile("" ::: "memory");
        bf16x8_t af[2][8];
#pragma unroll
        for (int q = 0; q < 2; ++q)
#pragma unroll
            for (int ks = 0; ks < 8; ++ks) af[q][ks] = *(const bf16x8_t*)(PT + ((size_t)lg * 256 + 32 * F.wave + 16 * q + n16) * 256 + 32 * ks + 8 * kq);
        WG_BAR();
#pragma unroll 2
        for (int ct = 0; ct < nct; ++ct) { const int chunk = c0 + 16 * ct + n16; bf16x8_t bfr[8];
#pragma unroll
            for (int ks = 0; ks < 8; ++ks) bfr[ks] = *(const LAS bf16x8_t*)(UL + (16 * ct + n16) * 528 + (2 * ks + (kq >> 1)) * 32 + (kq & 1) * 16);
            f32x4 acc0 = (f32x4){0.f, 0.f, 0.f, 0.f}, acc1 = acc0;
#pragma unroll
            for (int ks = 0; ks < 8; ++ks) { acc0 = __builtin_amdgcn_mfma_f32_16x16x32_bf16(af[0][ks], bfr[ks], acc0, 0, 0, 0); acc1 = __builtin_amdgcn_mfma_f32_16x16x32_bf16(af[1][ks], bfr[ks], acc1, 0, 0, 0); }
            float* o = CS + ((size_t)chunk * 32 + g) * 256 + 32 * F.wave + 4 * kq; *(f32x4*)o = acc0; *(f32x4*)(o + 16) = acc1; }
        WG_BAR();
    }
}
__device__ __forceinline__ void s5_carries(const Frame& F, const Args& a, int l) {
    const float* CS = (const float*)(a.ws + WS_CS); unsigned* CY = (unsigned*)(a.ws + WS_CY); const float* AP = (const float*)(a.ws + WS_APOW);
    for (int ci = F.gws; ci < 256; ci += F.NGW) {
        const int dir = ci & 1, g = (ci >> 1) & 31, b = ci >> 6; const int i = ((l * 2 + dir) * 32 + g) * 64 + F.lane;
        const float ar = AP[((size_t)i * 17 + 16) * 2], ai = AP[((size_t)i * 17 + 16) * 2 + 1]; float hr = 0.f, hi = 0.f;
        const size_t lane_off = (size_t)g * 256 + dir * 128 + 2 * F.lane;
#define S5_CIDX(step) ((step) < 16 ? 1024 + 16 * b + (dir ? 15 - (step) : (step)) : 256 * b + (dir ? 271 - (step) : (step) - 16))
        f32x2 sa[34], sb[34];
#pragma unroll
        for (int j = 0; j < 34; ++j) sa[j] = *(const f32x2*)(CS + (size_t)S5_CIDX(j) * 8192 + lane_off);
#pragma unroll 1
        for (int s0 = 0; s0 < 272; s0 += 68) {
#pragma unroll
            for (int j = 0; j < 34; ++j) sb[j] = *(const f32x2*)(CS + (size_t)S5_CIDX(s0 + 34 + j) * 8192 + lane_off);
#pragma unroll
            for (int j = 0; j < 34; ++j) { CY[((size_t)S5_CIDX(s0 + j) * 8192 + lane_off) >> 1] = pk2(hr, hi); const float nr = ar * hr - ai * hi + sa[j].x, ni = ar * hi + ai * hr + sa[j].y; hr = nr; hi = ni; }
            if (s0 + 68 < 272) {
#pragma unroll
                for (int j = 0; j < 34; ++j) sa[j] = *(const f32x2*)(CS + (size_t)S5_CIDX(s0 + 68 + j) * 8192 + lane_off); }
#pragma unroll
            for (int j = 0; j < 34; ++j) { CY[((size_t)S5_CIDX(s0 + 34 + j) * 8192 + lane_off) >> 1] = pk2(hr, hi); const float nr = ar * hr - ai * hi + sb[j].x, ni = ar * hi + ai * hr + sb[j].y; hr = nr; hi = ni; }
        }
#undef S5_CIDX
    }
}
__device__ __forceinline__ void s5_outputs(const Frame& F, const Args& a, int l, bool with_ctx) {
    const bf16* Z = (const bf16*)(a.ws + WS_Z); const bf16* KL = (const bf16*)(a.ws + WS_KL); const bf16* ET = (const bf16*)(a.ws + WS_ET); const bf16* CY = (const bf16*)(a.ws + WS_CY); bf16* GS = (bf16*)(a.ws + WS_GS);
    const int n16 = F.lane & 15, kq = F.lane >> 4; const int NI = with_ctx ? 384 : 256; LAS unsigned char* UL = F.lds + RING_OFF; LAS unsigned char* CL = UL + 128 * 528;
#pragma unroll 1
    for (int it = F.bid; it < NI; it += F.G) {
        const bool lat = it < 256; const int g = it & 31, c0 = lat ? 128 * (it >> 5) : 1024 + 16 * ((it - 256) >> 5), nct = lat ? 8 : 1; const int lg = l * 32 + g;
        s5_stage_u(F, Z, g, c0, nct * 16, UL);
        { v4u w[8];
#pragma unroll
          for (int j = 0; j < 8; ++j) { const int p0 = F.tid + j * NWAVES * 64, p = p0 < nct * 16 * 32 ? p0 : nct * 16 * 32 - 1; const int c = p >> 5, pc = p & 31; w[j] = *(const v4u*)(CY + ((size_t)(c0 + c) * 32 + g) * 256 + pc * 8); }
#pragma unroll
          for (int j = 0; j < 8; ++j) { const int p = F.tid + j * NWAVES * 64; if (p < nct * 16 * 32) { const int c = p >> 5, pc = p & 31; *(LAS v4u*)(CL + c * 528 + pc * 16) = w[j]; } } }
        asm volatile("" ::: "memory");
        bf16x8_t af[2][16];
#pragma unroll
        for (int q = 0; q < 2; ++q) { const int t = 2 * F.wave + q;
#pragma unroll
            for (int ks = 0; ks < 8; ++ks) { const int tp = 2 * ks + (kq >> 1); af[q][ks] = *(const bf16x8_t*)(KL + (((size_t)lg * 31 + (t - tp + 15)) * 16 + n16) * 16 + 8 * (kq & 1)); }
#pragma unroll
            for (int ks = 0; ks < 8; ++ks) af[q][8 + ks] = *(const bf16x8_t*)(ET + ((size_t)lg * 256 + t * 16 + n16) * 256 + 32 * ks + 8 * kq); }
        WG_BAR();
#pragma unroll 1
        for (int ct = 0; ct < nct; ++ct) { const int chunk = c0 + 16 * ct + n16; bf16x8_t bfr[16];
#pragma unroll
            for (int ks = 0; ks < 8; ++ks) bfr[ks] = *(const LAS bf16x8_t*)(UL + (16 * ct + n16) * 528 + (2 * ks + (kq >> 1)) * 32 + (kq & 1) * 16);
#pragma unroll
            for (int ks = 0; ks < 8; ++ks) bfr[8 + ks] = *(const LAS bf16x8_t*)(CL + (16 * ct + n16) * 528 + ks * 64 + kq * 16);
            f32x4 acc0 = (f32x4){0.f, 0.f, 0.f, 0.f}, acc1 = acc0;
#pragma unroll
            for (int ks = 0; ks < 16; ++ks) { acc0 = __builtin_amdgcn_mfma_f32_16x16x32_bf16(af[0][ks], bfr[ks], acc0, 0, 0, 0); acc1 = __builtin_amdgcn_mfma_f32_16x16x32_bf16(af[1][ks], bfr[ks], acc1, 0, 0, 0); }
            { const size_t r0 = (size_t)(chunk * 16 + 2 * F.wave); v2u w0, w1;
              w0.x = pk2(gelu_tanh(acc0[0]), gelu_tanh(acc0[1])); w0.y = pk2(gelu_tanh(acc0[2]), gelu_tanh(acc0[3])); w1.x = pk2(gelu_tanh(acc1[0]), gelu_tanh(acc1[1])); w1.y = pk2(gelu_tanh(acc1[2]), gelu_tanh(acc1[3]));
              *(v2u*)(GS + r0 * SSM_W + g * 16 + 4 * kq) = w0; *(v2u*)(GS + (r0 + 1) * SSM_W + g * 16 + 4 * kq) = w1; }
        }
        WG_BAR();
    }
}
__device__ __forceinline__ void gmlp_phase(const Frame& F, const Args& a, int l, bool with_ctx) {
    const bf16* Z = (const bf16*)(a.ws + WS_Z); bf16* CAT = (bf16*)(a.ws + WS_CAT); const bf16* WSB = (const bf16*)(a.ws + WS_WSB) + (size_t)l * 4 * 128 * 128;
    const float* lg = a.in[I_LNG] + l * GMLP_W; const float* lb = a.in[I_LNB] + l * GMLP_W; const float* bs = a.in[I_BS] + l * 512;
    constexpr int RS = 1056; const int n16 = F.lane & 15, kq = F.lane >> 4, q4 = (F.lane & 15) >> 2, p4 = F.lane & 3;
    const unsigned lds0 = (unsigned)(uintptr_t)(F.lds + RING_OFF);
    const int NU = with_ctx ? 136 : 128;
    float lgv[8], lbv[8];
#pragma unroll
    for (int j = 0; j < 8; ++j) { lgv[j] = lg[8 * F.lane + j]; lbv[j] = lb[8 * F.lane + j]; }
#pragma unroll 1
    for (int u = F.G - 1 - F.bid; u < NU; u += F.G) {
        const int rb = u * 128;
        v4u wrow[16];
#pragma unroll
        for (int jj = 0; jj < 16; ++jj) wrow[jj] = *(const v4u*)(Z + (size_t)(rb + 16 * F.wave + jj) * N_IN + OFF_GV + 8 * F.lane);
#pragma unroll
        for (int jj = 0; jj < 16; ++jj) { const int j = 16 * F.wave + jj;
            const v4u w = wrow[jj]; float e[8];
            e[0] = gelu_tanh(bflo(w.x)); e[1] = gelu_tanh(bfhi(w.x)); e[2] = gelu_tanh(bflo(w.y)); e[3] = gelu_tanh(bfhi(w.y)); e[4] = gelu_tanh(bflo(w.z)); e[5] = gelu_tanh(bfhi(w.z)); e[6] = gelu_tanh(bflo(w.w)); e[7] = gelu_tanh(bfhi(w.w));
            float s = 0.f;
#pragma unroll
            for (int k = 0; k < 8; ++k) s += e[k];
            const float mu = wave_sum(s) * (1.f / GMLP_W); float qq = 0.f;
#pragma unroll
            for (int k = 0; k < 8; ++k) { e[k] -= mu; qq += e[k] * e[k]; }
            const float rstd = __builtin_amdgcn_rsqf(wave_sum(qq) * (1.f / GMLP_W) + NORM_EPS);
#pragma unroll
            for (int k = 0; k < 8; ++k) e[k] = e[k] * rstd * lgv[k] + lbv[k];
            v4u o; o.x = pk2(e[0], e[1]); o.y = pk2(e[2], e[3]); o.z = pk2(e[4], e[5]); o.w = pk2(e[6], e[7]);
            *(LAS v4u*)(F.lds + RING_OFF + j * RS + 16 * F.lane) = o; }
        asm volatile("s_waitcnt lgkmcnt(0)\n\ts_barrier" ::: "memory");
#pragma unroll 1
        for (int g = 0; g < 4; ++g) {
            bf16x8_t af[4];
#pragma unroll
            for (int ks = 0; ks < 4; ++ks) af[ks] = *(const bf16x8_t*)(WSB + ((size_t)g * 128 + 16 * F.wave + n16) * 128 + 32 * ks + 8 * kq);
            const f32x4 bsv = *(const f32x4*)(bs + g * 128 + 16 * F.wave + 4 * kq);
            unsigned guv[8][4];
#pragma unroll
            for (int c8 = 0; c8 < 8; ++c8)
#pragma unroll
                for (int e = 0; e < 4; ++e) guv[c8][e] = (unsigned)Z[(size_t)(rb + 16 * F.wave + 4 * kq + e) * N_IN + OFF_GU + 16 * (g * 8 + c8) + n16];
#pragma unroll
            for (int c8 = 0; c8 < 8; ++c8) { const int ct = g * 8 + c8;
                const unsigned ab = lds0 + RS * (8 * kq + q4) + 32 * ct + 8 * p4;
                typedef short s16x4_t __attribute__((ext_vector_type(4))); s16x4_t t0[4], t1[4];
#pragma unroll
                for (int ks = 0; ks < 4; ++ks) { asm volatile("ds_read_b64_tr_b16 %0, %1" : "=&v"(t0[ks]) : "v"(ab + RS * 32 * ks) : "memory"); asm volatile("ds_read_b64_tr_b16 %0, %1" : "=&v"(t1[ks]) : "v"(ab + RS * (32 * ks + 4)) : "memory"); }
                asm volatile("s_waitcnt lgkmcnt(0)" ::: "memory"); __builtin_amdgcn_sched_barrier(0);
                f32x4 acc = (f32x4){0.f, 0.f, 0.f, 0.f};
#pragma unroll
                for (int ks = 0; ks < 4; ++ks) { const bf16x8_t bfr = (bf16x8_t){t0[ks][0], t0[ks][1], t0[ks][2], t0[ks][3], t1[ks][0], t1[ks][1], t1[ks][2], t1[ks][3]}; acc = __builtin_amdgcn_mfma_f32_16x16x32_bf16(af[ks], bfr, acc, 0, 0, 0); }
                const int ch = 16 * ct + n16;
#pragma unroll
                for (int e = 0; e < 4; ++e) { const size_t row = (size_t)(rb + 16 * F.wave + 4 * kq + e);
                    const float gu = __uint_as_float(guv[c8][e] << 16); CAT[row * DM + 1536 + ch] = (bf16)f2bf(gelu_tanh(gu) * (acc[e] + bsv[e])); }
            }
        }
        asm volatile("s_waitcnt lgkmcnt(0)\n\ts_barrier" ::: "memory");
    }
}


namespace pg8 {
__device__ __forceinline__ void rstd_table(const float* ssq, int pm, PG8_LAS float* rt, int tid) {
    if (tid < 256) { const f32x4* p = (const f32x4*)(ssq + (size_t)(pm * BM + tid) * 32); f32x4 s = p[0];
#pragma unroll
        for (int j = 1; j < 8; ++j) s = s + p[j];
        rt[tid] = __builtin_amdgcn_rsqf(((s[0] + s[1]) + (s[2] + s[3])) * (1.f / 2048.f) + 1e-6f); }
    asm volatile("s_waitcnt lgkmcnt(0)\n\ts_barrier" ::: "memory");
}
struct EpiIn {
    static constexpr bool PERM = true, AFTER_DRAIN = false, PERM_A = false;
    bf16_t* Z; const float* rstd_; const float* shw; const PG8_LAS float* rtab;
    __device__ __forceinline__ void operator()(const f32x4 (&acc)[2][2][4][2], const Unit& u, int wr, int wc, int fr, int fq) const {
        const bool lat = u.pm < 64, ropeq = u.pn < 4, ropek = u.pn == 4; const int mrow = lat ? (u.pm >> 4) : 4;
        const int col0 = u.pn * BM + wc * 32 + 8 * fq;
        f32x4 sh[2][2];
#pragma unroll
        for (int bj = 0; bj < 2; ++bj)
#pragma unroll
            for (int n = 0; n < 2; ++n) sh[bj][n] = *(const f32x4*)(shw + (size_t)mrow * (2816 + 11264) + col0 + bj * HALF + 4 * n);
        const float C2 = 0.125f * 1.4426950408889634f;
        if (!(lat && (ropeq || ropek))) {
            const float qs = ropeq ? C2 : 1.f;
#pragma unroll
            for (int ai = 0; ai < 2; ++ai)
#pragma unroll
                for (int m = 0; m < 4; ++m) { const size_t row = (size_t)u.pm * BM + ai * HALF + wr * 64 + m * 16 + fr; const float rq = rstd_[row] * qs;
#pragma unroll
                    for (int bj = 0; bj < 2; ++bj) { const f32x4 v0 = acc[ai][bj][m][0] * rq + sh[bj][0] * qs, v1 = acc[ai][bj][m][1] * rq + sh[bj][1] * qs;
                        u32x4 w; w.x = cvt_pk_bf16(v0[0], v0[1]); w.y = cvt_pk_bf16(v0[2], v0[3]); w.z = cvt_pk_bf16(v1[0], v1[1]); w.w = cvt_pk_bf16(v1[2], v1[3]);
                        *(u32x4*)(Z + row * 2816 + col0 + bj * HALF) = w; } }
        } else {
#pragma unroll
        for (int ai = 0; ai < 2; ++ai)
#pragma unroll
            for (int m = 0; m < 4; ++m) { const int r = ai * HALF + wr * 64 + m * 16 + fr; const size_t row = (size_t)u.pm * BM + r; const float rstd = rstd_[row];
                const int t = (int)(row & 4095); const PG8_LAS float* tp = rtab + ((wc & 1) ? (t & 63) : (t >> 6)) * 36 + (wc & 1) * 16 + 8 * (fq & 1) + 4 * (fq >> 1);
                const f32x4 cc = *(const PG8_LAS f32x4*)tp, ss = *(const PG8_LAS f32x4*)(tp + 64 * 36);
#pragma unroll
                for (int bj = 0; bj < 2; ++bj) { f32x4 v0 = acc[ai][bj][m][0] * rstd + sh[bj][0], v1 = acc[ai][bj][m][1] * rstd + sh[bj][1];
                    if (ropeq || bj == 0) {
#pragma unroll
                        for (int i = 0; i < 4; ++i) { auto a = __builtin_amdgcn_permlane32_swap(__float_as_uint(v0[i]), __float_as_uint(v1[i]), false, false);
                            const float x1 = __uint_as_float(a[0]), x2 = __uint_as_float(a[1]); const float o1 = x1 * cc[i] - x2 * ss[i], o2 = x1 * ss[i] + x2 * cc[i];
                            auto b = __builtin_amdgcn_permlane32_swap(__float_as_uint(o1), __float_as_uint(o2), false, false); v0[i] = __uint_as_float(b[0]); v1[i] = __uint_as_float(b[1]); } }
                    if (ropeq) { v0 = v0 * C2; v1 = v1 * C2; }
                    u32x4 w; w.x = cvt_pk_bf16(v0[0], v0[1]); w.y = cvt_pk_bf16(v0[2], v0[3]); w.z = cvt_pk_bf16(v1[0], v1[1]); w.w = cvt_pk_bf16(v1[2], v1[3]);
                    *(u32x4*)(Z + row * 2816 + col0 + bj * HALF) = w; } }
        }
    }
};
struct EpiUpConv {
    static constexpr bool PERM = false, AFTER_DRAIN = false, PERM_A = true;
    bf16_t* ACT; const float* rstd_; const float* shw; const float* cw; const float* cb; float* EG; float* EV; PG8_LAS float* edg;
    __device__ __forceinline__ void operator()(const f32x4 (&acc)[2][2][4][2], const Unit& u, int wr, int wc, int fr, int fq) const {
        const int mrow = u.pm < 64 ? (u.pm >> 4) : 4; const int colg = u.pn * BM + wc * 32 + 4 * fq, cl = wc * 32 + 4 * fq, cg0 = u.pn * HALF + cl;
        f32x4 shg[2], shv[2], w0[2], w1[2], w2[2], bb[2];
#pragma unroll
        for (int n = 0; n < 2; ++n) { shg[n] = *(const f32x4*)(shw + (size_t)mrow * (2816 + 11264) + colg + 16 * n); shv[n] = *(const f32x4*)(shw + (size_t)mrow * (2816 + 11264) + colg + HALF + 16 * n);
            w0[n] = *(const f32x4*)(cw + cg0 + 16 * n); w1[n] = *(const f32x4*)(cw + 5632 + cg0 + 16 * n); w2[n] = *(const f32x4*)(cw + 2 * 5632 + cg0 + 16 * n); bb[n] = *(const f32x4*)(cb + cg0 + 16 * n); }
        f32x4 g[2][4][2], v[2][4][2];
#pragma unroll
        for (int ai = 0; ai < 2; ++ai) { const f32x4 rs4 = *(const f32x4*)(rstd_ + (size_t)u.pm * BM + ai * HALF + wr * 64 + 4 * fr);
#pragma unroll
            for (int m = 0; m < 4; ++m)
#pragma unroll
                for (int n = 0; n < 2; ++n) { g[ai][m][n] = acc[ai][0][m][n] * rs4[m] + shg[n]; v[ai][m][n] = acc[ai][1][m][n] * rs4[m] + shv[n]; } }
#pragma unroll
        for (int ai = 0; ai < 2; ++ai) { const int blk = 2 * ai + wr;
            if (fr == 0 && blk > 0) {
#pragma unroll
                for (int n = 0; n < 2; ++n) *(PG8_LAS f32x4*)(edg + (2 * blk - 1) * 128 + cl + 16 * n) = g[ai][0][n]; }
            if (fr == 15 && blk < 3) {
#pragma unroll
                for (int n = 0; n < 2; ++n) *(PG8_LAS f32x4*)(edg + (2 * blk) * 128 + cl + 16 * n) = g[ai][3][n]; } }
        { float* eg = EG + ((size_t)(u.pm * 44 + u.pn) * 4) * 128 + cl; float* ev = EV + ((size_t)(u.pm * 44 + u.pn) * 2) * 128 + cl;
          if (wr == 0 && fr == 0) {
#pragma unroll
              for (int n = 0; n < 2; ++n) { *(f32x4*)(eg + 16 * n) = g[0][0][n]; *(f32x4*)(eg + 128 + 16 * n) = g[0][1][n]; *(f32x4*)(ev + 16 * n) = v[0][0][n]; } }
          if (wr == 1 && fr == 15) {
#pragma unroll
              for (int n = 0; n < 2; ++n) { *(f32x4*)(eg + 2 * 128 + 16 * n) = g[1][2][n]; *(f32x4*)(eg + 3 * 128 + 16 * n) = g[1][3][n]; *(f32x4*)(ev + 128 + 16 * n) = v[1][3][n]; } } }
        asm volatile("s_waitcnt lgkmcnt(0)\n\ts_barrier" ::: "memory");
#pragma unroll
        for (int ai = 0; ai < 2; ++ai) { const int blk = 2 * ai + wr;
#pragma unroll
            for (int n = 0; n < 2; ++n) { f32x4 top = {0.f, 0.f, 0.f, 0.f}, bot = top;
                if (blk > 0) top = *(const PG8_LAS f32x4*)(edg + (2 * (blk - 1)) * 128 + cl + 16 * n);
                if (blk < 3) bot = *(const PG8_LAS f32x4*)(edg + (2 * (blk + 1) - 1) * 128 + cl + 16 * n);
                f32x4 upv, dnv;
#pragma unroll
                for (int i = 0; i < 4; ++i) { upv[i] = __int_as_float(__builtin_amdgcn_update_dpp(__float_as_int(top[i]), __float_as_int(g[ai][3][n][i]), 0x111, 0xf, 0xf, false));
                                              dnv[i] = __int_as_float(__builtin_amdgcn_update_dpp(__float_as_int(bot[i]), __float_as_int(g[ai][0][n][i]), 0x101, 0xf, 0xf, false)); }
#pragma unroll
                for (int m = 0; m < 4; ++m) { const f32x4 up = m == 0 ? upv : g[ai][m == 0 ? 0 : m - 1][n], dn = m == 3 ? dnv : g[ai][m == 3 ? 3 : m + 1][n]; f32x4 o;
                    const f32x4 pre = __builtin_elementwise_fma(w0[n], up, __builtin_elementwise_fma(w1[n], g[ai][m][n], __builtin_elementwise_fma(w2[n], dn, bb[n])));
                    const f32x4 ea = pre * -1.4426950408889634f, pvv = pre * v[ai][m][n]; f32x4 den;
#pragma unroll
                    for (int i = 0; i < 4; ++i) den[i] = __builtin_amdgcn_exp2f(ea[i]);
                    den = den + 1.f;
#pragma unroll
                    for (int i = 0; i < 4; ++i) den[i] = __builtin_amdgcn_rcpf(den[i]);
                    o = pvv * den;
                    typedef unsigned u32x2_t __attribute__((ext_vector_type(2))); u32x2_t w; w.x = cvt_pk_bf16(o[0], o[1]); w.y = cvt_pk_bf16(o[2], o[3]);
                    *(u32x2_t*)(ACT + (size_t)(u.pm * BM + ai * HALF + wr * 64 + 4 * fr + m) * 5632 + cg0 + 16 * n) = w; } } }
    }
};
struct EpiRes {
    static constexpr bool PERM = false, AFTER_DRAIN = false, PERM_A = false;
    float* X; const float* Xr; const float* Xrc; const float* gate; const float* gsn; bf16_t* An; float* ssq;
    __device__ __forceinline__ void operator()(const f32x4 (&acc)[2][2][4][2], const Unit& u, int wr, int wc, int fr, int fq) const {
        const int row0 = u.pm * BM + wr * 64 + fr, col0 = u.pn * BM + wc * 32 + 4 * fq; const int mrow = u.pm < 64 ? (u.pm >> 4) : 4;
        f32x4 gv[2][2], sv[2][2];
#pragma unroll
        for (int bj = 0; bj < 2; ++bj)
#pragma unroll
            for (int n = 0; n < 2; ++n) { gv[bj][n] = *(const f32x4*)(gate + (size_t)mrow * (6 * 2048) + col0 + bj * HALF + n * 16); sv[bj][n] = gsn ? *(const f32x4*)(gsn + (size_t)mrow * 2048 + col0 + bj * HALF + n * 16) : (f32x4){0.f, 0.f, 0.f, 0.f}; }
#pragma unroll
        for (int ai = 0; ai < 2; ++ai)
#pragma unroll
            for (int mp = 0; mp < 2; ++mp) { f32x4 xin[2][2][2];
#pragma unroll
                for (int mm = 0; mm < 2; ++mm) { const size_t row = (size_t)(row0 + ai * HALF + (2 * mp + mm) * 16); const float* rowr = (u.pm < 64 ? Xr : Xrc) + row * 2048 + col0;
#pragma unroll
                    for (int bj = 0; bj < 2; ++bj)
#pragma unroll
                        for (int n = 0; n < 2; ++n) xin[mm][bj][n] = *(const f32x4*)(rowr + bj * HALF + n * 16); }
#pragma unroll
                for (int mm = 0; mm < 2; ++mm) { const int m = 2 * mp + mm; const size_t row = (size_t)(row0 + ai * HALF + m * 16); float* rowp = X + row * 2048 + col0; float q = 0.f;
#pragma unroll
                    for (int bj = 0; bj < 2; ++bj)
#pragma unroll
                        for (int n = 0; n < 2; ++n) { f32x4* p = (f32x4*)(rowp + bj * HALF + n * 16); const f32x4 x = xin[mm][bj][n] + gv[bj][n] * acc[ai][bj][m][n]; *p = x; q += (x[0] * x[0] + x[1] * x[1]) + (x[2] * x[2] + x[3] * x[3]);
                            if (gsn) { const f32x4 y = x * sv[bj][n]; typedef unsigned u32x2_t __attribute__((ext_vector_type(2))); u32x2_t w; w.x = cvt_pk_bf16(y[0], y[1]); w.y = cvt_pk_bf16(y[2], y[3]); *(u32x2_t*)(An + row * 2048 + col0 + bj * HALF + n * 16) = w; } }
                    if (gsn) { { auto r_ = __builtin_amdgcn_permlane16_swap(__float_as_uint(q), __float_as_uint(q), false, false); q = __uint_as_float(r_[0]) + __uint_as_float(r_[1]); }
                                { auto r_ = __builtin_amdgcn_permlane32_swap(__float_as_uint(q), __float_as_uint(q), false, false); q = __uint_as_float(r_[0]) + __uint_as_float(r_[1]); }
                                if (fq == 0) ssq[row * 32 + u.pn * 4 + wc] = q; } } }
    }
};
struct PieceOrder {
    int c0, G, np, nks, klen_b, uneven;
    __device__ __forceinline__ bool next(int i, Unit& u) const { const int c = c0 + i * G; if (c >= np) return false; const int ks = c % nks, t = c / nks; u.pn = t & 7; u.pm = 64 + (t >> 3); u.aux = ks;
        if (uneven) { u.kb = (11 * ks - (ks & 1)) * 128; u.nt = 10 + 2 * (ks & 1); } else { u.kb = ks * klen_b; u.nt = 0; } return true; }
    __device__ __forceinline__ void a_ready(const Unit&) const {}
    __device__ __forceinline__ void done(const Unit&) const {}
};
struct EpiSlab {
    static constexpr bool PERM = false, AFTER_DRAIN = false, PERM_A = false;
    float* S;
    __device__ __forceinline__ void operator()(const f32x4 (&acc)[2][2][4][2], const Unit& u, int wr, int wc, int fr, int fq) const {
        float* base = S + ((size_t)u.aux * 1024 + (size_t)(u.pm - 64) * BM + wr * 64 + fr) * 2048 + u.pn * BM + wc * 32 + 4 * fq;
#pragma unroll
        for (int ai = 0; ai < 2; ++ai)
#pragma unroll
            for (int m = 0; m < 4; ++m)
#pragma unroll
                for (int bj = 0; bj < 2; ++bj)
#pragma unroll
                    for (int n = 0; n < 2; ++n) *(f32x4*)(base + (size_t)(ai * HALF + m * 16) * 2048 + bj * HALF + n * 16) = acc[ai][bj][m][n];
    }
};
struct EpiNone { static constexpr bool PERM = false, AFTER_DRAIN = false, PERM_A = false; float* sink;
    __device__ __forceinline__ void operator()(const f32x4 (&acc)[2][2][4][2], const Unit& u, int wr, int wc, int fr, int fq) const { f32x4 s = acc[0][0][0][0];
#pragma unroll
        for (int a = 0; a < 2; ++a)
#pragma unroll
            for (int b = 0; b < 2; ++b)
#pragma unroll
                for (int m = 0; m < 4; ++m)
#pragma unroll
                    for (int n = 0; n < 2; ++n) s = s + acc[a][b][m][n];
        if (s[0] + s[1] + s[2] + s[3] == 1.2345e-33f) sink[0] = 1.f; } };
struct EpiGlu {
    static constexpr bool PERM = true, AFTER_DRAIN = false, PERM_A = false;
    const bf16_t* Gs; const float* bias; bf16_t* O; int ldo, ooff;
    __device__ __forceinline__ void operator()(const f32x4 (&acc)[2][2][4][2], const Unit& u, int wr, int wc, int fr, int fq) const {
        const int row0 = u.pm * BM + wr * 64 + fr, col0 = u.pn * BM + wc * 32 + 8 * fq;
        f32x4 bs[2][2];
#pragma unroll
        for (int bj = 0; bj < 2; ++bj) { bs[bj][0] = *(const f32x4*)(bias + col0 + bj * HALF); bs[bj][1] = *(const f32x4*)(bias + col0 + bj * HALF + 4); }
#pragma unroll
        for (int ai = 0; ai < 2; ++ai) { u32x4 gw[4][2];
#pragma unroll
            for (int m = 0; m < 4; ++m)
#pragma unroll
                for (int bj = 0; bj < 2; ++bj) gw[m][bj] = *(const u32x4*)(Gs + (size_t)(row0 + ai * HALF + m * 16) * 512 + col0 + bj * HALF);
#pragma unroll
            for (int m = 0; m < 4; ++m) { const size_t r = (size_t)(row0 + ai * HALF + m * 16);
#pragma unroll
                for (int bj = 0; bj < 2; ++bj) { const int c = col0 + bj * HALF; const f32x4 v0 = acc[ai][bj][m][0] + bs[bj][0], v1 = acc[ai][bj][m][1] + bs[bj][1]; const u32x4 g = gw[m][bj];
                    u32x4 w;
                    w.x = cvt_pk_bf16(__uint_as_float(g.x << 16) * __builtin_amdgcn_rcpf(1.f + __builtin_amdgcn_exp2f(v0[0] * -1.4426950408889634f)), __uint_as_float(g.x & 0xffff0000u) * __builtin_amdgcn_rcpf(1.f + __builtin_amdgcn_exp2f(v0[1] * -1.4426950408889634f)));
                    w.y = cvt_pk_bf16(__uint_as_float(g.y << 16) * __builtin_amdgcn_rcpf(1.f + __builtin_amdgcn_exp2f(v0[2] * -1.4426950408889634f)), __uint_as_float(g.y & 0xffff0000u) * __builtin_amdgcn_rcpf(1.f + __builtin_amdgcn_exp2f(v0[3] * -1.4426950408889634f)));
                    w.z = cvt_pk_bf16(__uint_as_float(g.z << 16) * __builtin_amdgcn_rcpf(1.f + __builtin_amdgcn_exp2f(v1[0] * -1.4426950408889634f)), __uint_as_float(g.z & 0xffff0000u) * __builtin_amdgcn_rcpf(1.f + __builtin_amdgcn_exp2f(v1[1] * -1.4426950408889634f)));
                    w.w = cvt_pk_bf16(__uint_as_float(g.w << 16) * __builtin_amdgcn_rcpf(1.f + __builtin_amdgcn_exp2f(v1[2] * -1.4426950408889634f)), __uint_as_float(g.w & 0xffff0000u) * __builtin_amdgcn_rcpf(1.f + __builtin_amdgcn_exp2f(v1[3] * -1.4426950408889634f)));
                    *(u32x4*)(O + r * ldo + ooff + c) = w; } } }
    }
};
}

constexpr int NP0 = 3, NPL = 11, NPH = NP0 + NPL * DEPTH + 1;
#ifndef MK_N_LAUNCHES
#define MK_N_LAUNCHES 1
#endif
__global__ void __launch_bounds__(NWAVES * 64, 2) mk_fwd(Args args) {
    extern __shared__ __attribute__((aligned(16))) unsigned char lds[];
    Frame F;
    F.lds = (LAS unsigned char*)lds; const int wave0 = __builtin_amdgcn_readfirstlane((int)threadIdx.x >> 6);
    F.tid = threadIdx.x; F.lane = F.tid & 63; F.wave = wave0; F.G = gridDim.x; F.bid = blockIdx.x; F.gw = 0; F.NGW = 0; F.gws = 0; F.gt = 0; F.NGT = 0;
    volatile LAS unsigned* MISC = (volatile LAS unsigned*)(F.lds + MISC_OFF);
    for (int u = F.tid; u < (LDS_BYTES - LDSCTL_OFF) / 4; u += NWAVES * 64) ((LAS unsigned*)(F.lds + LDSCTL_OFF))[u] = 0u;
    __syncthreads();
    const int lo = args.ph_lo, hi = args.ph_hi;
    unsigned* barw = (unsigned*)(args.ws + WS_CTL) + CW_BAR;
    XcdBarrier bar; bar.bar = barw; bar.x = 0; bar.st = nullptr;
    if (hi - lo > 1) bar = xcd_barrier_post(barw, MISC + 8);
#define IN(k) (lo <= (k) && (k) < hi)
#define FRESH() do { int w_ = wave0, b_ = (int)blockIdx.x, g_ = (int)gridDim.x, t_; asm volatile("" : "+s"(w_), "+s"(b_), "+s"(g_)); asm volatile("v_mbcnt_lo_u32_b32 %0, -1, 0\n\tv_mbcnt_hi_u32_b32 %0, -1, %0" : "=v"(t_)); t_ += w_ * 64; \
    F.wave = w_; F.bid = b_; F.G = g_; F.tid = t_; F.lane = t_ & 63; F.gw = b_ * NWAVES + w_; F.NGW = g_ * NWAVES; F.gws = w_ * g_ + b_; F.gt = b_ * (NWAVES * 64) + t_; F.NGT = g_ * NWAVES * 64; } while (0)
#define SEAM(k) do { if ((k) + 1 < hi) xcd_barrier(bar); } while (0)
#ifndef REP_MASK
#define REP_MASK 0
#endif
#define REP(kind) for (int rep_##kind = 0; rep_##kind < ((REP_MASK >> (kind)) & 1) + 1; ++rep_##kind)
#define PB() Args pa = args; { size_t z_ = 0; asm volatile("" : "+s"(z_)); pa.ws = args.ws + z_; } unsigned char* const ws = pa.ws
    if (IN(0)) REP(8) { PB(); FRESH(); p0a(F, pa); FRESH(); p0a_conv(F, pa); SEAM(0); }
    if (IN(1)) REP(9) { PB(); FRESH(); REP(10) { p0b_conv(F, pa); FRESH(); p0b(F, pa); FRESH(); } REP(11) { s5_tables(F, pa); } SEAM(1); }
    if (IN(2)) REP(12) { PB(); FRESH(); p0c(F, pa); SEAM(2); }
#pragma unroll 1
    for (int l = 0; l < DEPTH; ++l) {
        const int pb = NP0 + NPL * l; const bool last = l == DEPTH - 1;
        if (IN(pb + 0)) REP(1) { PB(); FRESH();
            pg8::Gemm g{(const bf16*)(ws + WS_A), w_in_t(ws, l), MA, N_IN, DM, DM}; pg8::StaticOrder S; S.init(MA, N_IN, F.G, F.bid);
            { const float* RC = (const float*)(ws + WS_ROPE); LAS float* tab = (LAS float*)(F.lds + ROPE_OFF);
              for (int i = F.tid; i < 2 * 64 * 32; i += NWAVES * 64) { const int cs = i >> 11, p = (i >> 5) & 63, j = i & 31; tab[cs * 64 * ROPE_STRIDE + p * ROPE_STRIDE + j] = RC[cs * SEQ * 32 + (j < 16 ? p * 64 : p) * 32 + j]; }
              WG_BAR(); }
            pg8::EpiIn E{(bf16*)(ws + WS_Z), (const float*)(ws + WS_RSTD), (const float*)(ws + WS_SHW) + (size_t)l * 5 * NSH, (const LAS float*)(F.lds + ROPE_OFF)};
            pg8::gemm_phase<pg8::EpiIn, pg8::StaticOrder, true, true>(F.lds + RING_OFF, g, S, E, F.wave);
            SEAM(pb + 0); }
        if (IN(pb + 1)) REP(2) { PB(); FRESH(); s5_chunk_states(F, pa, l); attn_phase(F, pa, l, !last); SEAM(pb + 1); }
        if (IN(pb + 2)) REP(3) { PB(); FRESH(); s5_carries(F, pa, l); gmlp_phase(F, pa, l, !last); SEAM(pb + 2); }
        if (IN(pb + 3)) REP(4) { PB(); FRESH(); s5_outputs(F, pa, l, !last); SEAM(pb + 3); }
        if (IN(pb + 4)) REP(5) { PB(); FRESH();
            pg8::Gemm g{(const bf16*)(ws + WS_GS), w_glu_t(ws, l), MA, SSM_W, SSM_W, SSM_W}; pg8::StaticOrder S; S.init(MA, SSM_W, F.G, F.bid);
            pg8::EpiGlu E{(const bf16*)(ws + WS_GS), pa.in[I_BGLU] + l * SSM_W, (bf16*)(ws + WS_CAT), DM, 1024};
            pg8::gemm_phase<pg8::EpiGlu, pg8::StaticOrder, true, true>(F.lds + RING_OFF, g, S, E, F.wave);
            SEAM(pb + 4); }
        if (IN(pb + 5)) { PB(); FRESH();
            { pg8::Gemm g{(const bf16*)(ws + WS_CAT), w_out_t(ws, l), ML, DM, DM, DM}; pg8::StaticOrder S; S.init(ML, DM, F.G, F.bid);
              pg8::EpiRes E{(float*)(ws + WS_XS), l == 0 ? pa.in[I_X] : (const float*)(ws + WS_XS), (const float*)(ws + WS_XS), (const float*)(ws + WS_MOD) + (size_t)l * 5 * NMOD + 2 * DM, (const float*)(ws + WS_GSV) + (size_t)(l * 2 + 1) * 5 * DM, (bf16*)(ws + WS_A), (float*)(ws + WS_SSQ) + (size_t)MA * 32};
              pg8::gemm_phase<pg8::EpiRes, pg8::StaticOrder, true, true>(F.lds + RING_OFF, g, S, E, F.wave); }
            if (!last) { FRESH();
              pg8::Gemm g{(const bf16*)(ws + WS_CAT), w_out_t(ws, l), MA, DM, 256, DM}; pg8::PieceOrder S{F.bid, F.G, 256, 8, 512, 0};
              pg8::EpiSlab E{(float*)(ws + WS_SLAB)};
              pg8::gemm_phase<pg8::EpiSlab, pg8::PieceOrder, true, true>(F.lds + RING_OFF, g, S, E, F.wave); }
            SEAM(pb + 5); }
        if (IN(pb + 6)) { PB(); FRESH(); lat_rstd(F, pa, 0); if (!last) ctx_reduce(F, pa, l, 0); SEAM(pb + 6); }
        if (IN(pb + 7)) REP(6) { PB(); FRESH();
            pg8::Gemm g{(const bf16*)(ws + WS_A), w_up_t(ws, l), MA, NUP, DM, DM}; pg8::StaticOrder S; S.init(last ? ML : MA, NUP, F.G, F.bid);
            pg8::EpiUpConv E{(bf16*)(ws + WS_ACT), (const float*)(ws + WS_RSTD) + MA, (const float*)(ws + WS_SHW) + (size_t)l * 5 * NSH + N_IN, pa.in[I_CW] + (size_t)l * 3 * DFF, pa.in[I_CB] + (size_t)l * DFF,
                                (float*)(ws + WS_EG), (float*)(ws + WS_EV), (LAS float*)(F.lds + EDG_OFF)};
            pg8::gemm_phase<pg8::EpiUpConv, pg8::StaticOrder, true, true>(F.lds + RING_OFF, g, S, E, F.wave);
            SEAM(pb + 7); }
        if (IN(pb + 7) && ((REP_MASK >> 13) & 1)) { PB(); FRESH();
            pg8::Gemm g{(const bf16*)(ws + WS_A), w_up_t(ws, l), MA, NUP, DM, DM}; pg8::StaticOrder S; S.init(MA, NUP, F.G, F.bid);
            pg8::EpiNone E{(float*)(ws + WS_EG)};
            pg8::gemm_phase<pg8::EpiNone, pg8::StaticOrder, true, true>(F.lds + RING_OFF, g, S, E, F.wave);
            xcd_barrier(bar); }
        if (IN(pb + 8)) REP(7) { PB(); FRESH(); conv_fixup(F, pa, l); SEAM(pb + 8); }
        if (IN(pb + 9)) { PB(); FRESH();
            { pg8::Gemm g{(const bf16*)(ws + WS_ACT), w_dn_t(ws, l), ML, DM, DFF, DFF}; pg8::StaticOrder S; S.init(ML, DM, F.G, F.bid);
              pg8::EpiRes E{(float*)(ws + WS_XS), (const float*)(ws + WS_XS), (const float*)(ws + WS_XS), (const float*)(ws + WS_MOD) + (size_t)l * 5 * NMOD + 5 * DM, last ? nullptr : (const float*)(ws + WS_GSV) + (size_t)((l + 1) * 2) * 5 * DM, (bf16*)(ws + WS_A), (float*)(ws + WS_SSQ)};
              pg8::gemm_phase<pg8::EpiRes, pg8::StaticOrder, true, true>(F.lds + RING_OFF, g, S, E, F.wave); }
            if (!last) { FRESH();
              pg8::Gemm g{(const bf16*)(ws + WS_ACT), w_dn_t(ws, l), MA, DM, 640, DFF}; pg8::PieceOrder S{F.bid, F.G, 256, 8, 0, 1};
              pg8::EpiSlab E{(float*)(ws + WS_SLAB)};
              pg8::gemm_phase<pg8::EpiSlab, pg8::PieceOrder, true, true>(F.lds + RING_OFF, g, S, E, F.wave); }
            SEAM(pb + 9); }
        if (IN(pb + 9) && ((REP_MASK >> 14) & 1)) { PB(); FRESH();
            pg8::Gemm g{(const bf16*)(ws + WS_ACT), w_dn_t(ws, l), ML, DM, DFF, DFF}; pg8::StaticOrder S; S.init(ML, DM, F.G, F.bid);
            pg8::EpiNone E{(float*)(ws + WS_EG)};
            pg8::gemm_phase<pg8::EpiNone, pg8::StaticOrder, true, true>(F.lds + RING_OFF, g, S, E, F.wave);
            xcd_barrier(bar); }
        if (IN(pb + 10) && !last) { PB(); FRESH(); lat_rstd(F, pa, 1); ctx_reduce(F, pa, l, 1); SEAM(pb + 10); }
    }
    if (IN(NPH - 1)) { PB(); FRESH(); final_norm(F, pa); }
#undef IN
#undef SEAM
}

extern "C" void kernel_launch(void* const* d_in, const int* in_sizes, int n_in, void* d_out, int out_size, void* d_ws, size_t ws_size, hipStream_t stream) {
    static int grid = 0;
    if (grid == 0) {
        if (n_in != N_INPUTS || in_sizes[0] != ML * DM || out_size != ML * DM || ws_size < WS_END2) {
            fprintf(stderr, "kernel_launch: unexpected shapes (n_in %d, in0 %d, out %d, ws %zu need %zu); nothing launched\n", n_in, n_in > 0 ? in_sizes[0] : -1, out_size, ws_size, (size_t)WS_END2); grid = -1; return; }
        int dev = 0, cus = 0, per_cu = 0;
        if (hipGetDevice(&dev) != hipSuccess || hipDeviceGetAttribute(&cus, hipDeviceAttributeMultiprocessorCount, dev) != hipSuccess) { fprintf(stderr, "kernel_launch: device query failed\n"); grid = -1; return; }
        if (hipFuncSetAttribute((const void*)mk_fwd, hipFuncAttributeMaxDynamicSharedMemorySize, LDS_BYTES) != hipSuccess) { fprintf(stderr, "kernel_launch: hipFuncSetAttribute failed\n"); grid = -1; return; }
        if (hipOccupancyMaxActiveBlocksPerMultiprocessor(&per_cu, (const void*)mk_fwd, NWAVES * 64, LDS_BYTES) != hipSuccess || per_cu < 1) { fprintf(stderr, "kernel_launch: occupancy query says %d blocks per CU\n", per_cu); }
        (void)hipGetLastError();
        grid = cus;
    }
    if (grid < 0) return;
    if (hipMemsetAsync((char*)d_ws + WS_CTL, 0, CTL_ZERO_BYTES, stream) != hipSuccess) { fprintf(stderr, "kernel_launch: memset failed\n"); return; }
    Args a{};
    for (int i = 0; i < N_INPUTS; ++i) a.in[i] = (const float*)d_in[i];
    a.out = (float*)d_out; a.ws = (unsigned char*)d_ws;
    if (MK_N_LAUNCHES == 1) { a.ph_lo = 0; a.ph_hi = NPH; hipLaunchKernelGGL(mk_fwd, dim3(grid), dim3(NWAVES * 64), LDS_BYTES, stream, a); }
    else { for (int p = 0; p < NPH; ++p) { a.ph_lo = p; a.ph_hi = p + 1; hipLaunchKernelGGL(mk_fwd, dim3(grid), dim3(NWAVES * 64), LDS_BYTES, stream, a); } }
    const hipError_t le = hipPeekAtLastError();
    if (le != hipSuccess) fprintf(stderr, "kernel_launch: launch failed: %s\n", hipGetErrorName(le));
}
```

Before: 7.224 ms.

## Overlap next-layer weight transposes with phases, retile transposes, pair-row A layout

Weight transposes for layers after the first now run inside the gmlp and GLU phases of the previous layer instead of all up front. The transpose tiles grow from 64x32 to 128x64 and are packed to bf16 in LDS. The down-projection GEMM reads its activation in a paired-row layout with a matching K-permuted weight transpose. The residual epilogue now shuffles accumulators with DPP so stores are 16-byte vectors, and the S5 power table is built by recurrence in a single wave rather than with per-k exp/cos. These moves cut up-front serial work and memory traffic, at the cost of larger LDS use, more register pressure in the transpose, and extra coupling between phases.

```diff
diff --git a/kernel.hip b/kernel.hip
--- a/kernel.hip
+++ b/kernel.hip
@@ -14,7 +14,7 @@
 __host__ __device__ __forceinline__ int perm32(int rho) { const int n = rho >> 4, i = rho & 15; return 8 * (i >> 2) + 4 * n + (i & 3); }
 
 struct Unit { int pm, pn, kb, nt, aux; };
-struct Gemm { const bf16_t* A; const bf16_t* Bt; int M, N, K, ld; };
+struct Gemm { const bf16_t* A; const bf16_t* Bt; int M, N, K, ld; int apair = 0; };
 
 struct StaticOrder {
     int nM, nN, nwg, G, c;
@@ -32,7 +32,7 @@
 __device__ __forceinline__ unsigned cvt_pk_bf16(float lo, float hi) { unsigned r; asm volatile("v_cvt_pk_bf16_f32 %0, %1, %2" : "=v"(r) : "v"(lo), "v"(hi)); return r; }
 typedef float f32x2 __attribute__((ext_vector_type(2)));
 template <int ACT  > struct EpiBf16 {
-    static constexpr bool PERM = true, AFTER_DRAIN = false, PERM_A = false; static_assert(ACT == 0 || ACT == 1, "EpiBf16: ACT is 0 (none) or 1 (gelu_pk)");
+    static constexpr bool PERM = true, AFTER_DRAIN = false, PERM_A = false, MFMA32 = false; static_assert(ACT == 0 || ACT == 1, "EpiBf16: ACT is 0 (none) or 1 (gelu_pk)");
     bf16_t* O; int ldc; const float* bias; int split_cols; size_t split_stride; float scale0;
     __device__ __forceinline__ void operator()(const f32x4 (&acc)[2][2][4][2], const Unit& u, int wr, int wc, int fr, int fq) const {
         const int row0 = u.pm * BM + wr * 64 + fr; int colt = u.pn * BM; bf16_t* base = O;
@@ -62,8 +62,9 @@
 #pragma unroll
     for (int i = 0; i < 2; ++i) { int R, C; stage_rc(tid * 16 + i * 8192, R, C); const int Rb = Epi::PERM ? ((R & ~31) + perm32(R & 31)) : R;
         const int Ra = Epi::PERM_A ? ((R & ~63) + 4 * (R & 15) + ((R >> 4) & 3)) : R;
-        voffA[i] = (unsigned)(Ra * K + C) * 2u; voffB[i] = (unsigned)(Rb * K + C) * 2u; }
+        voffA[i] = g.apair ? (unsigned)((Ra >> 1) * (4 * K) + (Ra & 1) * 64 + (C >> 5) * 128 + (C & 31) * 2) : (unsigned)(Ra * K + C) * 2u; voffB[i] = (unsigned)(Rb * K + C) * 2u; }
     const size_t kstep = (size_t)(BK * 2);
+    const size_t kstepA = g.apair ? 2 * kstep : kstep; const int kbsA = g.apair ? 2 : 1;
     const size_t hstep = (size_t)HALF * K * 2;
     const size_t tstep = 2 * hstep;
     const unsigned ldsw = (unsigned)wid * 1024u;
@@ -92,29 +93,29 @@
 #pragma unroll
                 for (int n = 0; n < 2; ++n) acc[a][b][m][n] = (f32x4){0.f, 0.f, 0.f, 0.f};
     bf16x8 At[4][2], B0[2][2], B1[2][2];
-    const char* cA = (const char*)g.A + (size_t)cur.pm * tstep + cur.kb; const char* cB = (const char*)g.Bt + (size_t)cur.pn * tstep + cur.kb;
+    const char* cA = (const char*)g.A + (size_t)cur.pm * tstep + (size_t)cur.kb * kbsA; const char* cB = (const char*)g.Bt + (size_t)cur.pn * tstep + cur.kb;
     S.a_ready(cur);
     if constexpr (SP2) {
         PG8_STAGE(PG8_SB(0, 0), cB, voffB); PG8_STAGE(PG8_SB(0, 1), cB + hstep, voffB); PG8_STAGE(PG8_SA(0, 0), cA, voffA); PG8_STAGE(PG8_SA(0, 1), cA + hstep, voffA);
         if (wr == 1) PG8_BAR;
         PG8_WAIT_V(2); PG8_BAR;
-        PG8_STAGE(PG8_SB(1, 0), cB + kstep, voffB); PG8_STAGE(PG8_SA(1, 0), cA + kstep, voffA); PG8_STAGE(PG8_SB(1, 1), cB + hstep + kstep, voffB);
+        PG8_STAGE(PG8_SB(1, 0), cB + kstep, voffB); PG8_STAGE(PG8_SA(1, 0), cA + kstepA, voffA); PG8_STAGE(PG8_SB(1, 1), cB + hstep + kstep, voffB);
         PG8_WAIT_V(6); PG8_BAR;
     } else {
         PG8_STAGE(PG8_SB(0, 0), cB, voffB); PG8_STAGE(PG8_SA(0, 0), cA, voffA); PG8_STAGE(PG8_SB(0, 1), cB + hstep, voffB); PG8_STAGE(PG8_SA(0, 1), cA + hstep, voffA);
         if (wr == 1) PG8_BAR;
         PG8_WAIT_V(4); PG8_BAR;
-        PG8_STAGE(PG8_SB(1, 0), cB + kstep, voffB); PG8_STAGE(PG8_SA(1, 0), cA + kstep, voffA); PG8_STAGE(PG8_SB(1, 1), cB + hstep + kstep, voffB);
+        PG8_STAGE(PG8_SB(1, 0), cB + kstep, voffB); PG8_STAGE(PG8_SA(1, 0), cA + kstepA, voffA); PG8_STAGE(PG8_SB(1, 1), cB + hstep + kstep, voffB);
         PG8_WAIT_V(6); PG8_BAR;
     }
     for (;;) {
         const bool has_next = S.next(ui + 1, nxt); const int nt = cur.nt ? cur.nt : nt0;
-        const char* nA = has_next ? (const char*)g.A + (size_t)nxt.pm * tstep + nxt.kb : cA; const char* nB = has_next ? (const char*)g.Bt + (size_t)nxt.pn * tstep + nxt.kb : cB;
+        const char* nA = has_next ? (const char*)g.A + (size_t)nxt.pm * tstep + (size_t)nxt.kb * kbsA : cA; const char* nB = has_next ? (const char*)g.Bt + (size_t)nxt.pn * tstep + nxt.kb : cB;
         for (int t = 0; t < nt; t += 2) {
             const bool last = (t == nt - 2);
-            const char* a1 = cA + (size_t)(t + 1) * kstep;
-            const char* a2 = last ? nA : cA + (size_t)(t + 2) * kstep; const char* b2 = last ? nB : cB + (size_t)(t + 2) * kstep;
-            const char* a3 = a2 + kstep; const char* b3 = b2 + kstep;
+            const char* a1 = cA + (size_t)(t + 1) * kstepA;
+            const char* a2 = last ? nA : cA + (size_t)(t + 2) * kstepA; const char* b2 = last ? nB : cB + (size_t)(t + 2) * kstep;
+            const char* a3 = a2 + kstepA; const char* b3 = b2 + kstep;
             if (last && has_next) S.a_ready(nxt);
             if constexpr (SP2) {
             PG8_LDB(B0, 0, 0); PG8_LDB(B1, 0, 1); PG8_SCHED; PG8_LDA(At, 0, 0); PG8_STAGE(PG8_SA(1, 1), a1 + hstep, voffA);
@@ -224,7 +225,7 @@
 constexpr int RT_OFF_UNUSED = 0;
 constexpr int LDSCTL_OFF = 135168, MISC_OFF = LDSCTL_OFF + 320;
 constexpr int ROPE_OFF = 136192, ROPE_STRIDE = 36;
-constexpr int LDS_BYTES = 154624;
+constexpr int LDS_BYTES = 156672;
 constexpr int NWAVES = 8;
 
 #define GAS __attribute__((address_space(1)))
@@ -341,60 +342,76 @@
 __device__ __forceinline__ int mod_row(int r) { return r < ML ? (r >> 12) : 4; }
 
 struct TrItem { const float* W; bf16* WT; const float* sh; float* shp; int K, N, item, upperm; };
-__device__ __forceinline__ void tr_load(const TrItem& d, int lane, float (&v)[32]) {
-    const int nblk = d.N / 32, kb = d.item / nblk, nb = d.item % nblk, k0 = 64 * kb, n0 = 32 * nb;
-#pragma unroll
-    for (int i = 0; i < 32; ++i) v[i] = d.W[(size_t)(k0 + 2 * i + (lane >> 5)) * d.N + n0 + (lane & 31)];
-}
-__device__ __forceinline__ void tr_finish(const TrItem& d, LAS float* scr, int lane, const float (&v)[32]) {
-    const int K = d.K, nblk = d.N / 32, kb = d.item / nblk, nb = d.item % nblk, k0 = 64 * kb, n0 = 32 * nb;
-    const int n0o = !d.upperm ? n0 : (n0 < DFF ? 256 * (n0 >> 7) + (n0 & 127) : 256 * ((n0 - DFF) >> 7) + 128 + ((n0 - DFF) & 127));
-#pragma unroll
-    for (int i = 0; i < 32; ++i) scr[(2 * i + (lane >> 5)) * 33 + (lane & 31)] = v[i];
+#define KPERM_SLOT(s_) (128 * (((s_) >> 2) & 1) + 32 * (((s_) >> 6) & 1) + 16 * (((s_) >> 5) & 1) + 4 * (((s_) >> 3) & 3) + ((s_) & 3))
+template <bool LIST_B> __device__ __forceinline__ void tr_load(const TrItem& d, int lane, float (&v)[128]) {
+    const int nblk = d.N / 64, kb = d.item / nblk, nb = d.item % nblk, k0 = 128 * kb, n0 = 64 * nb; const int kp = 256 * (kb >> 1) + 64 * (kb & 1);
+#pragma unroll
+    for (int i = 0; i < 128; ++i) v[i] = d.W[(size_t)(LIST_B ? kp + KPERM_SLOT(i) : k0 + i) * d.N + n0 + lane];
+}
+__device__ __forceinline__ void tr_finish(const TrItem& d, LAS unsigned* scr, LAS float* shl, int lane, const float (&v)[128]) {
+    const int K = d.K, nblk = d.N / 64, kb = d.item / nblk, nb = d.item % nblk, k0 = 128 * kb, n0 = 64 * nb;
+    const int n0o = d.upperm != 1 ? n0 : (n0 < DFF ? 256 * (n0 >> 7) + (n0 & 127) : 256 * ((n0 - DFF) >> 7) + 128 + ((n0 - DFF) & 127));
+#define K32_SLOT(s_) (((s_) & ~31) + 16 * (((s_) >> 2) & 1) + 4 * (((s_) >> 3) & 3) + ((s_) & 3))
+    if (d.upperm == 2) {
+#pragma unroll
+        for (int i = 0; i < 64; ++i) scr[i * 65 + lane] = pk2(v[K32_SLOT(2 * i)], v[K32_SLOT(2 * i + 1)]);
+    } else {
+#pragma unroll
+        for (int i = 0; i < 64; ++i) scr[i * 65 + lane] = pk2(v[2 * i], v[2 * i + 1]);
+    }
     if (d.sh) {
 #pragma unroll
-        for (int m = 0; m < 5; ++m) scr[64 * 33 + m * 64 + lane] = d.sh[(size_t)m * NMOD + k0 + lane]; }
+        for (int m = 0; m < 5; ++m) { const int kp = 256 * (kb >> 1) + 64 * (kb & 1); shl[m * 128 + lane] = d.sh[(size_t)m * NMOD + kp + KPERM_SLOT(lane)]; shl[m * 128 + 64 + lane] = d.sh[(size_t)m * NMOD + kp + KPERM_SLOT(64 + lane)]; } }
     LDS_WAIT(); asm volatile("" ::: "memory");
-    const int c = lane & 7;
-#pragma unroll
-    for (int j = 0; j < 4; ++j) { const int n = (lane >> 3) + 8 * j; const LAS float* s = scr + (8 * c) * 33 + n;
-        v4u o; o.x = pk2(s[0 * 33], s[1 * 33]); o.y = pk2(s[2 * 33], s[3 * 33]); o.z = pk2(s[4 * 33], s[5 * 33]); o.w = pk2(s[6 * 33], s[7 * 33]);
+    const int c = lane & 15;
+#pragma unroll
+    for (int j = 0; j < 16; ++j) { const int n = (lane >> 4) + 4 * j; const LAS unsigned* s = scr + (4 * c) * 65 + n;
+        v4u o; o.x = s[0]; o.y = s[65]; o.z = s[2 * 65]; o.w = s[3 * 65];
         *(GAS v4u*)(d.WT + (size_t)(n0o + n) * K + k0 + 8 * c) = o; }
-    if (d.sh) { const int n = lane & 31, hf = lane >> 5; float p[5] = {0.f, 0.f, 0.f, 0.f, 0.f};
-#pragma unroll
-        for (int i = 0; i < 32; ++i) { const float wv = scr[(32 * hf + i) * 33 + n];
-#pragma unroll
-            for (int m = 0; m < 5; ++m) p[m] += scr[64 * 33 + m * 64 + 32 * hf + i] * wv; }
-#pragma unroll
-        for (int m = 0; m < 5; ++m) { p[m] += __shfl_xor(p[m], 32); if (lane < 32) d.shp[(size_t)m * NSH + n0o + n] = p[m]; } }
+    if (d.sh) { float p[5] = {0.f, 0.f, 0.f, 0.f, 0.f};
+#pragma unroll
+        for (int i4 = 0; i4 < 32; ++i4) {
+#pragma unroll
+            for (int m = 0; m < 5; ++m) { const f32x4 sv = *(const LAS f32x4*)(shl + m * 128 + 4 * i4); p[m] += (sv.x * v[4 * i4] + sv.y * v[4 * i4 + 1]) + (sv.z * v[4 * i4 + 2] + sv.w * v[4 * i4 + 3]); } }
+#pragma unroll
+        for (int m = 0; m < 5; ++m) d.shp[(size_t)m * NSH + n0o + lane] = p[m]; }
     LDS_WAIT(); asm volatile("" ::: "memory");
 }
 __device__ __forceinline__ TrItem tr_decode_a(const Args& a, int it) {
-    constexpr int I_OUT = (DM / 64) * (DM / 32), I_DN = (DFF / 64) * (DM / 32), I_GLU = (SSM_W / 64) * (SSM_W / 32), I_LA = I_OUT + I_DN + I_GLU;
+    constexpr int I_OUT = (DM / 128) * (DM / 64), I_DN = (DFF / 128) * (DM / 64), I_GLU = (SSM_W / 128) * (SSM_W / 64), I_LA = I_OUT + I_DN + I_GLU;
     const int l = it / I_LA; int r = it % I_LA; unsigned char* ws = a.ws;
     if (r < I_OUT) return TrItem{a.in[I_WOUT] + (size_t)l * DM * DM, w_out_t(ws, l), nullptr, nullptr, DM, DM, r, 0}; r -= I_OUT;
-    if (r < I_DN) return TrItem{a.in[I_WDN] + (size_t)l * DFF * DM, w_dn_t(ws, l), nullptr, nullptr, DFF, DM, r, 0}; r -= I_DN;
+    if (r < I_DN) return TrItem{a.in[I_WDN] + (size_t)l * DFF * DM, w_dn_t(ws, l), nullptr, nullptr, DFF, DM, r, 2}; r -= I_DN;
     return TrItem{a.in[I_WGLU] + (size_t)l * SSM_W * SSM_W, w_glu_t(ws, l), nullptr, nullptr, SSM_W, SSM_W, r, 0};
 }
 __device__ __forceinline__ TrItem tr_decode_b(const Args& a, int it) {
-    constexpr int I_IN = (DM / 64) * (N_IN / 32), I_UP = (DM / 64) * (NUP / 32), I_LB = I_IN + I_UP;
+    constexpr int I_IN = (DM / 128) * (N_IN / 64), I_UP = (DM / 128) * (NUP / 64), I_LB = I_IN + I_UP;
     const int l = it / I_LB; int r = it % I_LB; unsigned char* ws = a.ws; const float* modl = (const float*)(ws + WS_MOD) + (size_t)l * 5 * NMOD; float* SHWP = (float*)(ws + WS_SHWP);
-    if (r < I_IN) { const int kb = r / (N_IN / 32); return TrItem{a.in[I_WIN] + (size_t)l * DM * N_IN, w_in_t(ws, l), modl, SHWP + (size_t)(kb * DEPTH + l) * 5 * NSH, DM, N_IN, r, 0}; } r -= I_IN;
-    const int kb = r / (NUP / 32); return TrItem{a.in[I_WUP] + (size_t)l * DM * NUP, w_up_t(ws, l), modl + 3 * DM, SHWP + (size_t)(kb * DEPTH + l) * 5 * NSH + N_IN, DM, NUP, r, 1};
-}
-template <bool LIST_B> __device__ __forceinline__ void tr_run(const Frame& F, const Args& a, LAS float* scr, int nitems) {
-#pragma unroll 1
-    for (int it = F.gw; it < nitems; it += 2 * F.NGW) {
-        const int itb = it + F.NGW; const bool hb = itb < nitems; float v0[32], v1[32];
-        tr_load(LIST_B ? tr_decode_b(a, it) : tr_decode_a(a, it), F.lane, v0);
-        if (hb) tr_load(LIST_B ? tr_decode_b(a, itb) : tr_decode_a(a, itb), F.lane, v1);
-        tr_finish(LIST_B ? tr_decode_b(a, it) : tr_decode_a(a, it), scr, F.lane, v0);
-        if (hb) tr_finish(LIST_B ? tr_decode_b(a, itb) : tr_decode_a(a, itb), scr, F.lane, v1);
-    }
+    if (r < I_IN) { const int kb = r / (N_IN / 64); return TrItem{a.in[I_WIN] + (size_t)l * DM * N_IN, w_in_t(ws, l), modl, SHWP + (size_t)(kb * DEPTH + l) * 5 * NSH, DM, N_IN, r, 0}; } r -= I_IN;
+    const int kb = r / (NUP / 64); return TrItem{a.in[I_WUP] + (size_t)l * DM * NUP, w_up_t(ws, l), modl + 3 * DM, SHWP + (size_t)(kb * DEPTH + l) * 5 * NSH + N_IN, DM, NUP, r, 1};
+}
+template <bool LIST_B> __device__ __forceinline__ void tr_run(const Frame& F, const Args& a, LAS unsigned* scr, LAS float* shl, int it0, int it1, int gw, int ngw) {
+#pragma unroll 1
+    for (int it = it0 + gw; it < it1; it += ngw) { float v[128];
+        tr_load<LIST_B>(LIST_B ? tr_decode_b(a, it) : tr_decode_a(a, it), F.lane, v);
+        tr_finish(LIST_B ? tr_decode_b(a, it) : tr_decode_a(a, it), scr, shl, F.lane, v);
+    }
+}
+constexpr int TR_I_LA = (DM / 128) * (DM / 64) + (DFF / 128) * (DM / 64) + (SSM_W / 128) * (SSM_W / 64);
+__device__ __forceinline__ void conv_next_a(const Frame& F, const Args& a, int ln, int h, int first, int nblk) {
+    const int lo = first < F.G ? first : 0, cnt = F.G - lo < nblk ? F.G - lo : nblk;
+    if (F.bid < lo || F.bid >= lo + cnt) return;
+    constexpr int SPL = 1408;
+    const int it0 = ln * TR_I_LA + (h ? SPL : 0), it1 = ln * TR_I_LA + (h ? TR_I_LA : SPL);
+    int gwl = (F.bid - lo) * NWAVES + F.wave, ngwl = cnt * NWAVES;
+    if (h == 0 && F.G == 256) {
+        if (F.wave < 2 || (F.wave == 2 && F.bid < 16)) return;
+        gwl = F.wave >= 3 ? (F.wave - 3) * 120 + F.bid : 600 + F.bid - 16; ngwl = 704; }
+    tr_run<false>(F, a, (LAS unsigned*)(F.lds + RING_OFF + F.wave * 16640), nullptr, it0, it1, gwl, ngwl);
 }
 __device__ __forceinline__ void p0a_conv(const Frame& F, const Args& a) {
-    { constexpr int I_LA = (DM / 64) * (DM / 32) + (DFF / 64) * (DM / 32) + (SSM_W / 64) * (SSM_W / 32);
-      tr_run<false>(F, a, (LAS float*)(F.lds + RING_OFF + 65536 + F.wave * 8704), DEPTH * I_LA); }
+    WG_BAR();
+    tr_run<false>(F, a, (LAS unsigned*)(F.lds + RING_OFF + F.wave * 16640), nullptr, 0, TR_I_LA, F.gw, F.NGW);
 }
 __device__ __forceinline__ void p0a(const Frame& F, const Args& a) {
     unsigned char* ws = a.ws;
@@ -422,16 +439,20 @@
           WG_BAR();
       } }
     { float* SA = (float*)(ws + WS_SA); float* SBR = (float*)(ws + WS_SBBR); float* SBI = (float*)(ws + WS_SBBI); float* APW = (float*)(ws + WS_APOW);
-      for (int it = F.gt; it < DEPTH * 2 * 32 * 64 * 18; it += F.NGT) { const int i = it / 18, k = it % 18;
+      if (F.wave == 0) {
+#pragma unroll 1
+      for (int i = F.bid * 64 + F.lane; i < DEPTH * 2 * 32 * 64; i += F.G * 64) {
           const double lr = a.in[I_LRE][i], li = a.in[I_LIM][i], dt = exp((double)a.in[I_LDT][i >> 6]);
-          if (k < 17) { const double mk = exp(lr * dt * k), an = li * dt * k; APW[(size_t)i * 34 + 2 * k] = (float)(mk * cos(an)); APW[(size_t)i * 34 + 2 * k + 1] = (float)(mk * sin(an)); }
-          else { const double mag = exp(lr * dt), ar = mag * cos(li * dt), ai = mag * sin(li * dt); const double den = lr * lr + li * li, nr = ar - 1.0;
-              const double fr = (nr * lr + ai * li) / den, fi = (ai * lr - nr * li) / den;
-              SA[2 * i] = (float)ar; SA[2 * i + 1] = (float)ai;
+          const double mag = exp(lr * dt), ar = mag * cos(li * dt), ai = mag * sin(li * dt); const double den = lr * lr + li * li, nr = ar - 1.0;
+          const double fr = (nr * lr + ai * li) / den, fi = (ai * lr - nr * li) / den;
+          SA[2 * i] = (float)ar; SA[2 * i + 1] = (float)ai;
+          double pr = 1.0, pi = 0.0;
+#pragma unroll 1
+          for (int k = 0; k <= 16; ++k) { APW[(size_t)i * 34 + 2 * k] = (float)pr; APW[(size_t)i * 34 + 2 * k + 1] = (float)pi; const double nr2 = pr * ar - pi * ai, ni2 = pr * ai + pi * ar; pr = nr2; pi = ni2; }
 #pragma unroll 4
-              for (int h = 0; h < 16; ++h) { const double br = a.in[I_BRE][(size_t)i * 16 + h], bi = a.in[I_BIM][(size_t)i * 16 + h];
-                  SBR[(size_t)i * 16 + h] = (float)(fr * br - fi * bi); SBI[(size_t)i * 16 + h] = (float)(fr * bi + fi * br); } }
-      } }
+          for (int h = 0; h < 16; ++h) { const double br = a.in[I_BRE][(size_t)i * 16 + h], bi = a.in[I_BIM][(size_t)i * 16 + h];
+              SBR[(size_t)i * 16 + h] = (float)(fr * br - fi * bi); SBI[(size_t)i * 16 + h] = (float)(fr * bi + fi * br); }
+      } } }
     { const float* wsf = a.in[I_WS]; bf16* WSB = (bf16*)(ws + WS_WSB); for (int i = F.gt; i < DEPTH * 4 * 128 * 128; i += F.NGT) WSB[i] = (bf16)f2bf(wsf[i]); }
     { float* RC = (float*)(ws + WS_ROPE); float* RS = RC + SEQ * 32;
       for (int i = F.gt; i < SEQ * 32; i += F.NGT) { const int t = i >> 5, j = i & 31, ax = j >> 4, f = j & 15;
@@ -441,8 +462,8 @@
 
 __device__ __forceinline__ void p0b_conv(const Frame& F, const Args& a) {
     unsigned char* ws = a.ws; const float* MOD = (const float*)(ws + WS_MOD); float* SHWP = (float*)(ws + WS_SHWP);
-    { constexpr int I_LB = (DM / 64) * (N_IN / 32) + (DM / 64) * (NUP / 32);
-      tr_run<true>(F, a, (LAS float*)(F.lds + RING_OFF + F.wave * 16384), DEPTH * I_LB); }
+    { constexpr int I_LB = (DM / 128) * (N_IN / 64) + (DM / 128) * (NUP / 64);
+      tr_run<true>(F, a, (LAS unsigned*)(F.lds + RING_OFF + F.wave * 16640), (LAS float*)(F.lds + ROPE_OFF + F.wave * 2560), 0, DEPTH * I_LB, F.gw, F.NGW); }
 }
 __device__ __forceinline__ void p0b(const Frame& F, const Args& a) {
     unsigned char* ws = a.ws; const float* MOD = (const float*)(ws + WS_MOD);
@@ -452,7 +473,7 @@
     { bf16* A = (bf16*)(ws + WS_A);
       for (int r = F.gw; r < MA; r += F.NGW) {
           const float* xrow = r < ML ? a.in[I_X] + (size_t)r * DM : a.in[I_CTX] + (size_t)(r - ML) * DM;
-          const f32x4* xr = (const f32x4*)xrow + F.lane; const float* gm = a.in[I_GMIX]; const float* sc = MOD + (size_t)mod_row(r) * NMOD + DM; v2u* o = (v2u*)(A + (size_t)r * DM) + F.lane; float s = 0.f;
+          const f32x4* xr = (const f32x4*)xrow + F.lane; const float* gm = a.in[I_GMIX]; const float* sc = MOD + (size_t)mod_row(r) * NMOD + DM; v2u* o = (v2u*)(A + (size_t)r * DM) + (16 * ((F.lane >> 3) & 3) + 8 * ((F.lane >> 2) & 1) + 2 * (F.lane & 3) + (F.lane >> 5)); float s = 0.f;
           f32x4 v[8], gg[8];
 #pragma unroll
           for (int j = 0; j < 8; ++j) { v[j] = xr[64 * j]; gg[j] = *(const f32x4*)(gm + 4 * F.lane + 256 * j) * (*(const f32x4*)(sc + 4 * F.lane + 256 * j) + 1.f); }
@@ -466,7 +487,7 @@
     { const float* SHWP = (const float*)(ws + WS_SHWP); float* SHW = (float*)(ws + WS_SHW);
       for (int i = F.gt; i < DEPTH * 5 * NSH; i += F.NGT) { float s = 0.f;
 #pragma unroll 8
-          for (int kb = 0; kb < 32; ++kb) s += SHWP[(size_t)kb * DEPTH * 5 * NSH + i];
+          for (int kb = 0; kb < 16; ++kb) s += SHWP[(size_t)kb * DEPTH * 5 * NSH + i];
           SHW[i] = s; } }
 
 }
@@ -479,7 +500,8 @@
         if (wh == 0) { gm = ep[2 * 128]; g0 = ep[3 * 128]; gp = en[0]; vv = EV[((size_t)(pm * 44 + pn) * 2 + 1) * 128 + cc]; }
         else { gm = ep[3 * 128]; g0 = en[0]; gp = en[128]; vv = EV[((size_t)((pm + 1) * 44 + pn) * 2) * 128 + cc]; }
         const float pre = cw[c] * gm + cw[DFF + c] * g0 + cw[2 * DFF + c] * gp + cb[c];
-        ACT[(size_t)(256 * (pm + 1) - 1 + wh) * DFF + c] = (bf16)f2bf(pre * sigmoidf(pre) * vv); }
+        { const int r = 256 * (pm + 1) - 1 + wh, c32 = c & 31, pos = (c & ~31) + 8 * ((c32 >> 2) & 3) + 4 * (c32 >> 4) + (c32 & 3);
+          *(bf16*)((char*)ACT + (size_t)(r >> 1) * (4 * DFF) + (size_t)(pos >> 5) * 128 + (r & 1) * 64 + (pos & 31) * 2) = (bf16)f2bf(pre * sigmoidf(pre) * vv); } }
 }
 __device__ __forceinline__ void lat_rstd(const Frame& F, const Args& a, int stage) {
     const float* SSQ = (const float*)(a.ws + WS_SSQ) + (stage == 0 ? (size_t)MA * 32 : 0); float* RST = (float*)(a.ws + WS_RSTD) + (stage == 0 ? MA : 0);
@@ -502,7 +524,7 @@
 #pragma unroll
         for (int j = 0; j < 8; ++j) { const int k = 4 * F.lane + 256 * j; const f32x4 p = pp[j];
             const f32x4 x = xx[j] + *(const f32x4*)(gate + k) * p; *(f32x4*)(XS + row * DM + k) = x; s += (x.x * x.x + x.y * x.y) + (x.z * x.z + x.w * x.w);
-            const f32x4 y = x * *(const f32x4*)(gsn + k); v2u w; w.x = pk2(y.x, y.y); w.y = pk2(y.z, y.w); *(v2u*)(A + row * DM + k) = w; }
+            const f32x4 y = x * *(const f32x4*)(gsn + k); v2u w; w.x = pk2(y.x, y.y); w.y = pk2(y.z, y.w); *(v2u*)(A + row * DM + 256 * j + 4 * (16 * ((F.lane >> 3) & 3) + 8 * ((F.lane >> 2) & 1) + 2 * (F.lane & 3) + (F.lane >> 5))) = w; }
         s = wave_sum(s); if (F.lane == 0) RST[row] = __builtin_amdgcn_rsqf(s * (1.f / DM) + NORM_EPS);
     }
 }
@@ -716,7 +738,7 @@
     const int n16 = F.lane & 15, kq = F.lane >> 4; LAS unsigned char* UL = F.lds + RING_OFF;
 #pragma unroll 1
     for (int it = F.bid; it < 384; it += F.G) {
-        const bool lat = it < 256; const int g = it & 31, c0 = lat ? 128 * (it >> 5) : 1024 + 16 * ((it - 256) >> 5), nct = lat ? 8 : 1; const int lg = l * 32 + g;
+        const bool lat = it < 256; const int v_ = lat ? it : it - 256, j_ = v_ >> 3; const int g = 4 * (v_ & 7) + (j_ & 3), c0 = lat ? 128 * (j_ >> 2) : 1024 + 16 * (j_ >> 2), nct = lat ? 8 : 1;        const int lg = l * 32 + g;
         s5_stage_u(F, Z, g, c0, nct * 16, UL); asm volatile("" ::: "memory");
         bf16x8_t af[2][8];
 #pragma unroll
@@ -737,7 +759,8 @@
 }
 __device__ __forceinline__ void s5_carries(const Frame& F, const Args& a, int l) {
     const float* CS = (const float*)(a.ws + WS_CS); unsigned* CY = (unsigned*)(a.ws + WS_CY); const float* AP = (const float*)(a.ws + WS_APOW);
-    for (int ci = F.gws; ci < 256; ci += F.NGW) {
+    const bool remap = F.G == 256;
+    for (int ci = remap ? (F.bid < 120 && F.wave < 3 ? F.wave * 120 + F.bid : 256) : F.gws; ci < 256; ci += remap ? 256 : F.NGW) {
         const int dir = ci & 1, g = (ci >> 1) & 31, b = ci >> 6; const int i = ((l * 2 + dir) * 32 + g) * 64 + F.lane;
         const float ar = AP[((size_t)i * 17 + 16) * 2], ai = AP[((size_t)i * 17 + 16) * 2 + 1]; float hr = 0.f, hi = 0.f;
         const size_t lane_off = (size_t)g * 256 + dir * 128 + 2 * F.lane;
@@ -765,7 +788,7 @@
     const int n16 = F.lane & 15, kq = F.lane >> 4; const int NI = with_ctx ? 384 : 256; LAS unsigned char* UL = F.lds + RING_OFF; LAS unsigned char* CL = UL + 128 * 528;
 #pragma unroll 1
     for (int it = F.bid; it < NI; it += F.G) {
-        const bool lat = it < 256; const int g = it & 31, c0 = lat ? 128 * (it >> 5) : 1024 + 16 * ((it - 256) >> 5), nct = lat ? 8 : 1; const int lg = l * 32 + g;
+        const bool lat = it < 256; const int v_ = lat ? it : it - 256, j_ = v_ >> 3; const int g = 4 * (v_ & 7) + (j_ & 3), c0 = lat ? 128 * (j_ >> 2) : 1024 + 16 * (j_ >> 2), nct = lat ? 8 : 1;        const int lg = l * 32 + g;
         s5_stage_u(F, Z, g, c0, nct * 16, UL);
         { v4u w[8];
 #pragma unroll
@@ -833,12 +856,10 @@
             bf16x8_t af[4];
 #pragma unroll
             for (int ks = 0; ks < 4; ++ks) af[ks] = *(const bf16x8_t*)(WSB + ((size_t)g * 128 + 16 * F.wave + n16) * 128 + 32 * ks + 8 * kq);
-            const f32x4 bsv = *(const f32x4*)(bs + g * 128 + 16 * F.wave + 4 * kq);
-            unsigned guv[8][4];
-#pragma unroll
-            for (int c8 = 0; c8 < 8; ++c8)
-#pragma unroll
-                for (int e = 0; e < 4; ++e) guv[c8][e] = (unsigned)Z[(size_t)(rb + 16 * F.wave + 4 * kq + e) * N_IN + OFF_GU + 16 * (g * 8 + c8) + n16];
+            const float bsv = bs[g * 128 + 16 * F.wave + n16];
+            v2u guv[8];
+#pragma unroll
+            for (int c8 = 0; c8 < 8; ++c8) guv[c8] = *(const v2u*)(Z + (size_t)(rb + 16 * F.wave + n16) * N_IN + OFF_GU + 16 * (g * 8 + c8) + 4 * kq);
 #pragma unroll
             for (int c8 = 0; c8 < 8; ++c8) { const int ct = g * 8 + c8;
                 const unsigned ab = lds0 + RS * (8 * kq + q4) + 32 * ct + 8 * p4;
@@ -848,11 +869,10 @@
                 asm volatile("s_waitcnt lgkmcnt(0)" ::: "memory"); __builtin_amdgcn_sched_barrier(0);
                 f32x4 acc = (f32x4){0.f, 0.f, 0.f, 0.f};
 #pragma unroll
-                for (int ks = 0; ks < 4; ++ks) { const bf16x8_t bfr = (bf16x8_t){t0[ks][0], t0[ks][1], t0[ks][2], t0[ks][3], t1[ks][0], t1[ks][1], t1[ks][2], t1[ks][3]}; acc = __builtin_amdgcn_mfma_f32_16x16x32_bf16(af[ks], bfr, acc, 0, 0, 0); }
-                const int ch = 16 * ct + n16;
-#pragma unroll
-                for (int e = 0; e < 4; ++e) { const size_t row = (size_t)(rb + 16 * F.wave + 4 * kq + e);
-                    const float gu = __uint_as_float(guv[c8][e] << 16); CAT[row * DM + 1536 + ch] = (bf16)f2bf(gelu_tanh(gu) * (acc[e] + bsv[e])); }
+                for (int ks = 0; ks < 4; ++ks) { const bf16x8_t bfr = (bf16x8_t){t0[ks][0], t0[ks][1], t0[ks][2], t0[ks][3], t1[ks][0], t1[ks][1], t1[ks][2], t1[ks][3]}; acc = __builtin_amdgcn_mfma_f32_16x16x32_bf16(bfr, af[ks], acc, 0, 0, 0); }
+                { const size_t row = (size_t)(rb + 16 * F.wave + n16); const v2u gw = guv[c8];
+                  const float o0 = gelu_tanh(__uint_as_float(gw.x << 16)) * (acc[0] + bsv), o1 = gelu_tanh(__uint_as_float(gw.x & 0xffff0000u)) * (acc[1] + bsv), o2 = gelu_tanh(__uint_as_float(gw.y << 16)) * (acc[2] + bsv), o3 = gelu_tanh(__uint_as_float(gw.y & 0xffff0000u)) * (acc[3] + bsv);
+                  v2u w; w.x = pk2(o0, o1); w.y = pk2(o2, o3); *(v2u*)(CAT + row * DM + 1536 + 16 * ct + 4 * kq) = w; }
             }
         }
         asm volatile("s_waitcnt lgkmcnt(0)\n\ts_barrier" ::: "memory");
@@ -943,7 +963,7 @@
               for (int n = 0; n < 2; ++n) { *(f32x4*)(eg + 2 * 128 + 16 * n) = g[1][2][n]; *(f32x4*)(eg + 3 * 128 + 16 * n) = g[1][3][n]; *(f32x4*)(ev + 128 + 16 * n) = v[1][3][n]; } } }
         asm volatile("s_waitcnt lgkmcnt(0)\n\ts_barrier" ::: "memory");
 #pragma unroll
-        for (int ai = 0; ai < 2; ++ai) { const int blk = 2 * ai + wr;
+        for (int ai = 0; ai < 2; ++ai) { const int blk = 2 * ai + wr; unsigned wres[2][4][2];
 #pragma unroll
             for (int n = 0; n < 2; ++n) { f32x4 top = {0.f, 0.f, 0.f, 0.f}, bot = top;
                 if (blk > 0) top = *(const PG8_LAS f32x4*)(edg + (2 * (blk - 1)) * 128 + cl + 16 * n);
@@ -962,20 +982,29 @@
 #pragma unroll
                     for (int i = 0; i < 4; ++i) den[i] = __builtin_amdgcn_rcpf(den[i]);
                     o = pvv * den;
-                    typedef unsigned u32x2_t __attribute__((ext_vector_type(2))); u32x2_t w; w.x = cvt_pk_bf16(o[0], o[1]); w.y = cvt_pk_bf16(o[2], o[3]);
-                    *(u32x2_t*)(ACT + (size_t)(u.pm * BM + ai * HALF + wr * 64 + 4 * fr + m) * 5632 + cg0 + 16 * n) = w; } } }
+                    wres[n][m][0] = cvt_pk_bf16(o[0], o[1]); wres[n][m][1] = cvt_pk_bf16(o[2], o[3]); } }
+            { const bool hi = fr >= 8; const int tr0 = u.pm * BM + ai * HALF + wr * 64 + 4 * (fr & 7);
+              char* lb = (char*)ACT + (size_t)(tr0 >> 1) * (4 * 5632) + (size_t)(u.pn * 4 + wc) * 128 + (hi ? 64 : 0) + 16 * fq;
+#pragma unroll
+              for (int mp = 0; mp < 2; ++mp) { u32x4 p0 = {wres[0][2 * mp][0], wres[0][2 * mp][1], wres[1][2 * mp][0], wres[1][2 * mp][1]}, p1 = {wres[0][2 * mp + 1][0], wres[0][2 * mp + 1][1], wres[1][2 * mp + 1][0], wres[1][2 * mp + 1][1]}, rv;
+#pragma unroll
+                  for (int i = 0; i < 4; ++i) { const unsigned sd = hi ? p0[i] : p1[i]; rv[i] = (unsigned)__builtin_amdgcn_update_dpp(0, (int)sd, 0x128, 0xf, 0xf, false); }
+                  u32x4 s1, s2;
+#pragma unroll
+                  for (int i = 0; i < 4; ++i) { s1[i] = hi ? rv[i] : p0[i]; s2[i] = hi ? p1[i] : rv[i]; }
+                  *(u32x4*)(lb + (size_t)mp * (4 * 5632)) = s1; *(u32x4*)(lb + (size_t)(16 + mp) * (4 * 5632)) = s2; } } }
     }
 };
 struct EpiRes {
     static constexpr bool PERM = false, AFTER_DRAIN = false, PERM_A = false;
     float* X; const float* Xr; const float* Xrc; const float* gate; const float* gsn; bf16_t* An; float* ssq;
     __device__ __forceinline__ void operator()(const f32x4 (&acc)[2][2][4][2], const Unit& u, int wr, int wc, int fr, int fq) const {
-        const int row0 = u.pm * BM + wr * 64 + fr, col0 = u.pn * BM + wc * 32 + 4 * fq; const int mrow = u.pm < 64 ? (u.pm >> 4) : 4;
-        f32x4 gv[2][2], sv[2][2];
-#pragma unroll
-        for (int bj = 0; bj < 2; ++bj)
-#pragma unroll
-            for (int n = 0; n < 2; ++n) { gv[bj][n] = *(const f32x4*)(gate + (size_t)mrow * (6 * 2048) + col0 + bj * HALF + n * 16); sv[bj][n] = gsn ? *(const f32x4*)(gsn + (size_t)mrow * 2048 + col0 + bj * HALF + n * 16) : (f32x4){0.f, 0.f, 0.f, 0.f}; }
+        typedef unsigned u32x2_t __attribute__((ext_vector_type(2)));
+        const bool hi = fr >= 8;
+        const int row0 = u.pm * BM + wr * 64 + (fr & 7), col0 = u.pn * BM + wc * 32 + (hi ? 16 : 0) + 4 * fq; const int mrow = u.pm < 64 ? (u.pm >> 4) : 4;
+        f32x4 gv[2], sv[2];
+#pragma unroll
+        for (int bj = 0; bj < 2; ++bj) { gv[bj] = *(const f32x4*)(gate + (size_t)mrow * (6 * 2048) + col0 + bj * HALF); sv[bj] = gsn ? *(const f32x4*)(gsn + (size_t)mrow * 2048 + col0 + bj * HALF) : (f32x4){0.f, 0.f, 0.f, 0.f}; }
 #pragma unroll
         for (int ai = 0; ai < 2; ++ai)
 #pragma unroll
@@ -985,17 +1014,29 @@
 #pragma unroll
                     for (int bj = 0; bj < 2; ++bj)
 #pragma unroll
-                        for (int n = 0; n < 2; ++n) xin[mm][bj][n] = *(const f32x4*)(rowr + bj * HALF + n * 16); }
-#pragma unroll
-                for (int mm = 0; mm < 2; ++mm) { const int m = 2 * mp + mm; const size_t row = (size_t)(row0 + ai * HALF + m * 16); float* rowp = X + row * 2048 + col0; float q = 0.f;
-#pragma unroll
-                    for (int bj = 0; bj < 2; ++bj)
-#pragma unroll
-                        for (int n = 0; n < 2; ++n) { f32x4* p = (f32x4*)(rowp + bj * HALF + n * 16); const f32x4 x = xin[mm][bj][n] + gv[bj][n] * acc[ai][bj][m][n]; *p = x; q += (x[0] * x[0] + x[1] * x[1]) + (x[2] * x[2] + x[3] * x[3]);
-                            if (gsn) { const f32x4 y = x * sv[bj][n]; typedef unsigned u32x2_t __attribute__((ext_vector_type(2))); u32x2_t w; w.x = cvt_pk_bf16(y[0], y[1]); w.y = cvt_pk_bf16(y[2], y[3]); *(u32x2_t*)(An + row * 2048 + col0 + bj * HALF + n * 16) = w; } }
-                    if (gsn) { { auto r_ = __builtin_amdgcn_permlane16_swap(__float_as_uint(q), __float_as_uint(q), false, false); q = __uint_as_float(r_[0]) + __uint_as_float(r_[1]); }
-                                { auto r_ = __builtin_amdgcn_permlane32_swap(__float_as_uint(q), __float_as_uint(q), false, false); q = __uint_as_float(r_[0]) + __uint_as_float(r_[1]); }
-                                if (fq == 0) ssq[row * 32 + u.pn * 4 + wc] = q; } } }
+                        for (int j = 0; j < 2; ++j) xin[mm][bj][j] = *(const f32x4*)(rowr + (size_t)j * 8 * 2048 + bj * HALF); }
+#pragma unroll
+                for (int mm = 0; mm < 2; ++mm) { const int m = 2 * mp + mm; const size_t row = (size_t)(row0 + ai * HALF + m * 16); float* rowp = X + row * 2048 + col0; float q0 = 0.f, q1 = 0.f; u32x4 wa0 = {0u, 0u, 0u, 0u}, wa1 = {0u, 0u, 0u, 0u};
+#pragma unroll
+                    for (int bj = 0; bj < 2; ++bj) { const f32x4 a0 = acc[ai][bj][m][0], a1 = acc[ai][bj][m][1]; f32x4 rv;
+#pragma unroll
+                        for (int i = 0; i < 4; ++i) { const float sd = hi ? a0[i] : a1[i]; rv[i] = __int_as_float(__builtin_amdgcn_update_dpp(0, __float_as_int(sd), 0x128, 0xf, 0xf, false)); }
+                        f32x4 s0, s1;
+#pragma unroll
+                        for (int i = 0; i < 4; ++i) { s0[i] = hi ? rv[i] : a0[i]; s1[i] = hi ? a1[i] : rv[i]; }
+                        const f32x4 x0 = xin[mm][bj][0] + gv[bj] * s0, x1 = xin[mm][bj][1] + gv[bj] * s1;
+                        *(f32x4*)(rowp + bj * HALF) = x0; *(f32x4*)(rowp + (size_t)8 * 2048 + bj * HALF) = x1;
+                        q0 += (x0[0] * x0[0] + x0[1] * x0[1]) + (x0[2] * x0[2] + x0[3] * x0[3]); q1 += (x1[0] * x1[0] + x1[1] * x1[1]) + (x1[2] * x1[2] + x1[3] * x1[3]);
+                        if (gsn) { const f32x4 y0 = x0 * sv[bj], y1 = x1 * sv[bj]; wa0[2 * bj] = cvt_pk_bf16(y0[0], y0[1]); wa0[2 * bj + 1] = cvt_pk_bf16(y0[2], y0[3]); wa1[2 * bj] = cvt_pk_bf16(y1[0], y1[1]); wa1[2 * bj + 1] = cvt_pk_bf16(y1[2], y1[3]); } }
+                    if (gsn) { bf16_t* ap = An + row * 2048 + u.pn * BM + 64 * wc + (hi ? 32 : 0) + 8 * fq;
+                        *(u32x4*)ap = wa0; *(u32x4*)(ap + (size_t)8 * 2048) = wa1; }
+                    if (gsn) {
+                        { auto r_ = __builtin_amdgcn_permlane16_swap(__float_as_uint(q0), __float_as_uint(q0), false, false); q0 = __uint_as_float(r_[0]) + __uint_as_float(r_[1]); }
+                        { auto r_ = __builtin_amdgcn_permlane32_swap(__float_as_uint(q0), __float_as_uint(q0), false, false); q0 = __uint_as_float(r_[0]) + __uint_as_float(r_[1]); }
+                        { auto r_ = __builtin_amdgcn_permlane16_swap(__float_as_uint(q1), __float_as_uint(q1), false, false); q1 = __uint_as_float(r_[0]) + __uint_as_float(r_[1]); }
+                        { auto r_ = __builtin_amdgcn_permlane32_swap(__float_as_uint(q1), __float_as_uint(q1), false, false); q1 = __uint_as_float(r_[0]) + __uint_as_float(r_[1]); }
+                        q0 += __int_as_float(__builtin_amdgcn_update_dpp(0, __float_as_int(q0), 0x128, 0xf, 0xf, false)); q1 += __int_as_float(__builtin_amdgcn_update_dpp(0, __float_as_int(q1), 0x128, 0xf, 0xf, false));
+                        if (fq == 0 && !hi) { ssq[row * 32 + u.pn * 4 + wc] = q0; ssq[(row + 8) * 32 + u.pn * 4 + wc] = q1; } } } }
     }
 };
 struct PieceOrder {
@@ -1084,7 +1125,7 @@
 #endif
 #define REP(kind) for (int rep_##kind = 0; rep_##kind < ((REP_MASK >> (kind)) & 1) + 1; ++rep_##kind)
 #define PB() Args pa = args; { size_t z_ = 0; asm volatile("" : "+s"(z_)); pa.ws = args.ws + z_; } unsigned char* const ws = pa.ws
-    if (IN(0)) REP(8) { PB(); FRESH(); p0a(F, pa); FRESH(); p0a_conv(F, pa); SEAM(0); }
+    if (IN(0)) REP(8) { PB(); FRESH(); REP(16) { p0a(F, pa); FRESH(); } REP(17) { p0a_conv(F, pa); FRESH(); } SEAM(0); }
     if (IN(1)) REP(9) { PB(); FRESH(); REP(10) { p0b_conv(F, pa); FRESH(); p0b(F, pa); FRESH(); } REP(11) { s5_tables(F, pa); } SEAM(1); }
     if (IN(2)) REP(12) { PB(); FRESH(); p0c(F, pa); SEAM(2); }
 #pragma unroll 1
@@ -1099,12 +1140,13 @@
             pg8::gemm_phase<pg8::EpiIn, pg8::StaticOrder, true, true>(F.lds + RING_OFF, g, S, E, F.wave);
             SEAM(pb + 0); }
         if (IN(pb + 1)) REP(2) { PB(); FRESH(); s5_chunk_states(F, pa, l); attn_phase(F, pa, l, !last); SEAM(pb + 1); }
-        if (IN(pb + 2)) REP(3) { PB(); FRESH(); s5_carries(F, pa, l); gmlp_phase(F, pa, l, !last); SEAM(pb + 2); }
+        if (IN(pb + 2)) REP(3) { PB(); FRESH(); s5_carries(F, pa, l); gmlp_phase(F, pa, l, !last); if (!last) { FRESH(); conv_next_a(F, pa, l + 1, 0, 0, 120); } SEAM(pb + 2); }
         if (IN(pb + 3)) REP(4) { PB(); FRESH(); s5_outputs(F, pa, l, !last); SEAM(pb + 3); }
         if (IN(pb + 4)) REP(5) { PB(); FRESH();
             pg8::Gemm g{(const bf16*)(ws + WS_GS), w_glu_t(ws, l), MA, SSM_W, SSM_W, SSM_W}; pg8::StaticOrder S; S.init(MA, SSM_W, F.G, F.bid);
             pg8::EpiGlu E{(const bf16*)(ws + WS_GS), pa.in[I_BGLU] + l * SSM_W, (bf16*)(ws + WS_CAT), DM, 1024};
             pg8::gemm_phase<pg8::EpiGlu, pg8::StaticOrder, true, true>(F.lds + RING_OFF, g, S, E, F.wave);
+            if (!last) { FRESH(); conv_next_a(F, pa, l + 1, 1, 136, 120); }
             SEAM(pb + 4); }
         if (IN(pb + 5)) { PB(); FRESH();
             { pg8::Gemm g{(const bf16*)(ws + WS_CAT), w_out_t(ws, l), ML, DM, DM, DM}; pg8::StaticOrder S; S.init(ML, DM, F.G, F.bid);
@@ -1129,16 +1171,16 @@
             xcd_barrier(bar); }
         if (IN(pb + 8)) REP(7) { PB(); FRESH(); conv_fixup(F, pa, l); SEAM(pb + 8); }
         if (IN(pb + 9)) { PB(); FRESH();
-            { pg8::Gemm g{(const bf16*)(ws + WS_ACT), w_dn_t(ws, l), ML, DM, DFF, DFF}; pg8::StaticOrder S; S.init(ML, DM, F.G, F.bid);
+            { pg8::Gemm g{(const bf16*)(ws + WS_ACT), w_dn_t(ws, l), ML, DM, DFF, DFF, 1}; pg8::StaticOrder S; S.init(ML, DM, F.G, F.bid);
               pg8::EpiRes E{(float*)(ws + WS_XS), (const float*)(ws + WS_XS), (const float*)(ws + WS_XS), (const float*)(ws + WS_MOD) + (size_t)l * 5 * NMOD + 5 * DM, last ? nullptr : (const float*)(ws + WS_GSV) + (size_t)((l + 1) * 2) * 5 * DM, (bf16*)(ws + WS_A), (float*)(ws + WS_SSQ)};
               pg8::gemm_phase<pg8::EpiRes, pg8::StaticOrder, true, true>(F.lds + RING_OFF, g, S, E, F.wave); }
             if (!last) { FRESH();
-              pg8::Gemm g{(const bf16*)(ws + WS_ACT), w_dn_t(ws, l), MA, DM, 640, DFF}; pg8::PieceOrder S{F.bid, F.G, 256, 8, 0, 1};
+              pg8::Gemm g{(const bf16*)(ws + WS_ACT), w_dn_t(ws, l), MA, DM, 640, DFF, 1}; pg8::PieceOrder S{F.bid, F.G, 256, 8, 0, 1};
               pg8::EpiSlab E{(float*)(ws + WS_SLAB)};
               pg8::gemm_phase<pg8::EpiSlab, pg8::PieceOrder, true, true>(F.lds + RING_OFF, g, S, E, F.wave); }
             SEAM(pb + 9); }
         if (IN(pb + 9) && ((REP_MASK >> 14) & 1)) { PB(); FRESH();
-            pg8::Gemm g{(const bf16*)(ws + WS_ACT), w_dn_t(ws, l), ML, DM, DFF, DFF}; pg8::StaticOrder S; S.init(ML, DM, F.G, F.bid);
+            pg8::Gemm g{(const bf16*)(ws + WS_ACT), w_dn_t(ws, l), ML, DM, DFF, DFF, 1}; pg8::StaticOrder S; S.init(ML, DM, F.G, F.bid);
             pg8::EpiNone E{(float*)(ws + WS_EG)};
             pg8::gemm_phase<pg8::EpiNone, pg8::StaticOrder, true, true>(F.lds + RING_OFF, g, S, E, F.wave);
             xcd_barrier(bar); }
```

Measured after the change: 6.991 ms. 3.2% less time.
